# Kernel optimization log

Hardware: AMD Instinct MI355X
Metric: run time of the kernel (lower is better)

## Reference

```python
"""Hybrid bidirectional encoder layer (1 layer) with parallel head groups.

Inputs:
  x         (BATCH, SEQ, D_MODEL)   residual stream
  norm_w    (D_MODEL,)              pre-RMSNorm gain
  w_in      (D_MODEL, 4*CONV_WIDTH + 4*ATTN_WIDTH)  single combined input projection
  conv_w    (CONV_K, CONV_WIDTH)    depthwise centred width-3 convolution
  conv_b    (CONV_WIDTH,)           convolution bias
  q_norm_w  (HEAD_DIM,)             per-head query RMS gain (QK-norm)
  k_norm_w  (HEAD_DIM,)             per-head key RMS gain (QK-norm)
  rel_bias  (NUM_BUCKETS, ATTN_HEADS)  T5 relative-position bias table (shared by all layers)
  w_out     (MIX_WIDTH, D_MODEL)    single output projection over concatenated head groups
Output:
  (BATCH, SEQ, D_MODEL)
"""
import math
import jax, jax.numpy as jnp
from jax import lax

D_MODEL = 1024
BATCH = 2
SEQ = 16384
DEPTH = 1

MIX_WIDTH = D_MODEL
CONV_WIDTH = MIX_WIDTH // 2
ATTN_HEADS = 8
HEAD_DIM = (MIX_WIDTH - CONV_WIDTH) // ATTN_HEADS
ATTN_WIDTH = ATTN_HEADS * HEAD_DIM
CONV_K = 3
DILATED_CONFIGS = ((128, 1), (512, 4), (2048, 16))
Q_BLOCK = 128
NUM_BUCKETS = 32
MAX_DISTANCE = 1024
EPS = 1e-6
NEG = -1e30


def rmsnorm(x, w):
    xf = x.astype(jnp.float32)
    y = xf * lax.rsqrt(jnp.mean(xf * xf, axis=-1, keepdims=True) + EPS)
    return (y * w.astype(jnp.float32)).astype(x.dtype)


def t5_bucket(rel):
    """Bidirectional T5 bucket of rel = key_pos - query_pos (tokens), int32 -> int32 in [0, NUM_BUCKETS)."""
    half_b = NUM_BUCKETS // 2
    max_exact = half_b // 2
    ret = jnp.where(rel > 0, half_b, 0)
    n = jnp.abs(rel)
    nf = jnp.maximum(n, 1).astype(jnp.float32)
    large = max_exact + (jnp.log(nf / max_exact) / math.log(MAX_DISTANCE / max_exact)
                         * (half_b - max_exact)).astype(jnp.int32)
    large = jnp.minimum(large, half_b - 1)
    return ret + jnp.where(n < max_exact, n, large)


def dilated_window_attention(q, k, v, rel_bias, window, dilation):
    """Centred dilated sliding-window attention for one (window, dilation) pair.

    q, k, v: (b, s, nh, dh) (already QK-normed). Each query at i attends to i + dilation*j,
    j in [-window/(2*dilation), window/(2*dilation)]. Keys are gathered by stride: the
    sequence is split into `dilation` residue classes, each a contiguous sequence on which
    the pattern becomes a band of half-width `half`, swept in Q_BLOCK-query banded blocks.
    Returns output (b, s, nh, dh) float32 and log-sum-exp of the logits (b, s, nh).
    """
    b, s, nh, dh = q.shape
    half = window // (2 * dilation)
    length = s // dilation
    n_blk = -(-length // Q_BLOCK)
    padded = n_blk * Q_BLOCK
    kb_len = Q_BLOCK + 2 * half
    bd = b * dilation

    def to_residue(t):
        t = t.reshape(b, length, dilation, nh, dh)
        return t.transpose(0, 2, 3, 1, 4).reshape(bd, nh, length, dh)

    qr = jnp.pad(to_residue(q), ((0, 0), (0, 0), (0, padded - length), (0, 0)))
    qr = qr.reshape(bd, nh, n_blk, Q_BLOCK, dh)
    pad_kv = ((0, 0), (0, 0), (half, padded - length + half), (0, 0))
    kr = jnp.pad(to_residue(k), pad_kv)
    vr = jnp.pad(to_residue(v), pad_kv)

    key_idx = jnp.arange(n_blk)[:, None] * Q_BLOCK + jnp.arange(kb_len)[None, :]
    kblk = kr[:, :, key_idx]
    vblk = vr[:, :, key_idx]

    logits = jnp.einsum('bhnqd,bhnkd->bhnqk', qr, kblk,
                        preferred_element_type=jnp.float32) * (dh ** -0.5)

    rel = jnp.arange(kb_len)[None, :] - half - jnp.arange(Q_BLOCK)[:, None]
    band = jnp.abs(rel) <= half
    buckets = t5_bucket(jnp.clip(rel, -half, half) * dilation)
    bias = rel_bias[buckets].astype(jnp.float32).transpose(2, 0, 1)
    key_pos = key_idx - half
    key_ok = (key_pos >= 0) & (key_pos < length)
    mask = band[None, :, :] & key_ok[:, None, :]
    logits = jnp.where(mask[None, None], logits + bias[None, :, None], NEG)

    m = jnp.max(logits, axis=-1, keepdims=True)
    p = jnp.exp(logits - m)
    denom = jnp.sum(p, axis=-1, keepdims=True)
    o = jnp.einsum('bhnqk,bhnkd->bhnqd', p, vblk.astype(jnp.float32)) / denom
    lse = (m + jnp.log(denom))[..., 0]

    o = o.reshape(bd, nh, padded, dh)[:, :, :length]
    o = o.reshape(b, dilation, nh, length, dh).transpose(0, 3, 1, 2, 4).reshape(b, s, nh, dh)
    lse = lse.reshape(bd, nh, padded)[:, :, :length]
    lse = lse.reshape(b, dilation, nh, length).transpose(0, 3, 1, 2).reshape(b, s, nh)
    return o, lse


def short_gated_conv(u, gate_b, gate_c, conv_w, conv_b):
    """y = B * conv_w3(C * u), depthwise centred width-3 convolution. u: (b, s, CONV_WIDTH)."""
    pad = (CONV_K - 1) // 2
    z = lax.conv_general_dilated(gate_c * u, conv_w[:, None, :].astype(u.dtype),
                                 window_strides=(1,), padding=((pad, pad),),
                                 dimension_numbers=('NWC', 'WIO', 'NWC'),
                                 feature_group_count=CONV_WIDTH)
    return gate_b * (z + conv_b.astype(u.dtype))


def setup_inputs(seed: int = 0) -> dict:
    key = jax.random.key(seed)
    ks = jax.random.split(key, 9)
    proj_cols = 4 * CONV_WIDTH + 4 * ATTN_WIDTH
    x = jax.random.normal(ks[0], (BATCH, SEQ, D_MODEL), jnp.float32)
    norm_w = 1.0 + 0.05 * jax.random.normal(ks[1], (D_MODEL,), jnp.float32)
    w_in = jax.random.normal(ks[2], (D_MODEL, proj_cols), jnp.float32) * D_MODEL ** -0.5
    conv_w = jax.random.normal(ks[3], (CONV_K, CONV_WIDTH), jnp.float32) * CONV_K ** -0.5
    conv_b = 0.01 * jax.random.normal(ks[4], (CONV_WIDTH,), jnp.float32)
    q_norm_w = 1.0 + 0.05 * jax.random.normal(ks[5], (HEAD_DIM,), jnp.float32)
    k_norm_w = 1.0 + 0.05 * jax.random.normal(ks[6], (HEAD_DIM,), jnp.float32)
    rel_bias = 0.5 * jax.random.normal(ks[7], (NUM_BUCKETS, ATTN_HEADS), jnp.float32)
    w_out = jax.random.normal(ks[8], (MIX_WIDTH, D_MODEL), jnp.float32) * MIX_WIDTH ** -0.5
    return {"x": x, "norm_w": norm_w, "w_in": w_in, "conv_w": conv_w, "conv_b": conv_b,
            "q_norm_w": q_norm_w, "k_norm_w": k_norm_w, "rel_bias": rel_bias, "w_out": w_out}


def reference(x, norm_w, w_in, conv_w, conv_b, q_norm_w, k_norm_w, rel_bias, w_out):
    b, s, _ = x.shape
    for _layer in range(DEPTH):
        h = rmsnorm(x, norm_w)
        proj = jnp.einsum('bsd,de->bse', h, w_in)
        c, a = CONV_WIDTH, ATTN_WIDTH
        splits = [c, 2 * c, 3 * c, 4 * c, 4 * c + a, 4 * c + 2 * a, 4 * c + 3 * a]
        u, g_b, g_c, z_conv, q, k, v, z_attn = jnp.split(proj, splits, axis=-1)

        y_conv = short_gated_conv(u, g_b, g_c, conv_w, conv_b) * jax.nn.silu(z_conv)

        q = rmsnorm(q.reshape(b, s, ATTN_HEADS, HEAD_DIM), q_norm_w)
        k = rmsnorm(k.reshape(b, s, ATTN_HEADS, HEAD_DIM), k_norm_w)
        v = v.reshape(b, s, ATTN_HEADS, HEAD_DIM)
        outs, lses = [], []
        for window, dilation in DILATED_CONFIGS:
            o_i, lse_i = dilated_window_attention(q, k, v, rel_bias, window, dilation)
            outs.append(o_i)
            lses.append(lse_i)
        mix = jax.nn.softmax(jnp.stack(lses, axis=0), axis=0)
        o = jnp.einsum('gbsh,gbshd->bshd', mix, jnp.stack(outs, axis=0))
        y_attn = o.reshape(b, s, ATTN_WIDTH).astype(x.dtype) * jax.nn.silu(z_attn)

        y = jnp.concatenate([y_conv, y_attn], axis=-1)
        x = x + jnp.einsum('bse,ed->bsd', y, w_out)
    return x
```

## Files before the change

kernel.hip:

```cpp
#include <hip/hip_runtime.h>
#include <cstdio>
#include <cstdint>

#ifndef STAGE
#define STAGE 4
#endif

namespace pg8 {
#define PG8_LAS __attribute__((address_space(3)))
typedef unsigned short bf16_t;
typedef short bf16x8 __attribute__((ext_vector_type(8)));
typedef float f32x4 __attribute__((ext_vector_type(4)));
typedef unsigned u32x4 __attribute__((ext_vector_type(4)));
typedef unsigned u32x2 __attribute__((ext_vector_type(2)));
constexpr int BM = 256, BK = 64, HALF = 128, HTB = HALF * BK * 2, STAGE_BYTES = 8 * HTB, NXCD = 8, WGM = 8;

__host__ __device__ __forceinline__ int lds_byte(int r, int c) { const int st = (r >> 4) * 2 + (c >> 5), rr = r & 15, cc = c & 31, ob = rr * 64 + cc * 2; return st * 1024 + (ob ^ (((ob >> 9) & 1) << 5)); }
__host__ __device__ __forceinline__ void stage_rc(int b, int& R, int& C) { const int st = b / 1024, sb = b % 1024, swz = sb ^ (((sb >> 9) & 1) << 5); R = (st >> 1) * 16 + swz / 64; C = (st & 1) * 32 + (swz % 64) / 2; }

struct Unit { int pm, pn; };
struct Gemm { const bf16_t* A; const bf16_t* Bt; int M, N, K; };

struct StaticOrder {
    int nM, nN, nwg, G, c;
    __host__ __device__ void init(int M, int N, int G_, int c_) { nM = M / BM; nN = N / BM; nwg = nM * nN; G = G_; c = c_; }
    __host__ __device__ bool next(int i, Unit& u) const {
        const long L = (long)i * G + c; if (L >= nwg) return false;
        int wgid = (int)L; { const int q = nwg / NXCD, r = nwg % NXCD, xcd = wgid % NXCD, off = wgid / NXCD; wgid = (xcd < r ? xcd * (q + 1) : r * (q + 1) + (xcd - r) * q) + off; }
        const int nig = WGM * nN, gid = wgid / nig, fm = gid * WGM, gsz = (nM - fm) < WGM ? (nM - fm) : WGM;
        u.pm = fm + ((wgid % nig) % gsz); u.pn = (wgid % nig) / gsz; return true;
    }
};

__device__ __forceinline__ unsigned cvt_pk_bf16(float lo, float hi) { unsigned r; asm volatile("v_cvt_pk_bf16_f32 %0, %1, %2" : "=v"(r) : "v"(lo), "v"(hi)); return r; }
__device__ __forceinline__ float silu_f(float z) { return z * __builtin_amdgcn_rcpf(1.f + __builtin_amdgcn_exp2f(-1.4426950408889634f * z)); }

struct EpiProj {
    static constexpr bool PERM = false, AFTER_DRAIN = false;
    bf16_t *T, *G, *QKVZ; const float *qw, *kw;
    __device__ __forceinline__ void operator()(const f32x4 (&acc)[2][2][4][2], const Unit& u, int wr, int wc, int fr, int fq) const {
        const int row0 = u.pm * BM + wr * 64 + fr;
        if (u.pn < 8) {
            const int ch0 = 64 * u.pn + 16 * wc + 4 * fq;
#pragma unroll
            for (int ai = 0; ai < 2; ++ai)
#pragma unroll
                for (int m = 0; m < 4; ++m) {
                    const size_t off = (size_t)(row0 + ai * HALF + m * 16) * 512 + ch0;
                    const f32x4 uu = acc[ai][0][m][0], gb = acc[ai][0][m][1], gc = acc[ai][1][m][0], z = acc[ai][1][m][1];
                    f32x4 t = gc * uu, g;
#pragma unroll
                    for (int i = 0; i < 4; ++i) g[i] = gb[i] * silu_f(z[i]);
                    u32x2 tw, gw; tw.x = cvt_pk_bf16(t[0], t[1]); tw.y = cvt_pk_bf16(t[2], t[3]); gw.x = cvt_pk_bf16(g[0], g[1]); gw.y = cvt_pk_bf16(g[2], g[3]);
                    *(u32x2*)(T + off) = tw; *(u32x2*)(G + off) = gw;
                }
        } else {
            const int grp = (u.pn - 8) >> 1, head = 4 * ((u.pn - 8) & 1) + wc;
            bf16_t* dst = QKVZ + (size_t)grp * (size_t)(16u << 20);
            const int col0 = head * 64 + 8 * fq;
            f32x4 wv[2][2];
            if (grp < 2) { const float* w = grp == 0 ? qw : kw;
#pragma unroll
                for (int bj = 0; bj < 2; ++bj)
#pragma unroll
                    for (int n = 0; n < 2; ++n) wv[bj][n] = *(const f32x4*)(w + 32 * bj + 8 * fq + 4 * n); }
            const float sc = grp == 0 ? 0.125f * 1.4426950408889634f : 1.f;
#pragma unroll
            for (int ai = 0; ai < 2; ++ai)
#pragma unroll
                for (int m = 0; m < 4; ++m) {
                    f32x4 v[2][2];
#pragma unroll
                    for (int bj = 0; bj < 2; ++bj)
#pragma unroll
                        for (int n = 0; n < 2; ++n) v[bj][n] = acc[ai][bj][m][n];
                    if (grp < 2) {
                        float ss = 0.f;
#pragma unroll
                        for (int bj = 0; bj < 2; ++bj)
#pragma unroll
                            for (int n = 0; n < 2; ++n) ss += (v[bj][n][0] * v[bj][n][0] + v[bj][n][1] * v[bj][n][1]) + (v[bj][n][2] * v[bj][n][2] + v[bj][n][3] * v[bj][n][3]);
                        ss += __shfl_xor(ss, 16); ss += __shfl_xor(ss, 32);
                        const float rs = __builtin_amdgcn_rsqf(ss * (1.f / 64.f) + 1e-6f) * sc;
#pragma unroll
                        for (int bj = 0; bj < 2; ++bj)
#pragma unroll
                            for (int n = 0; n < 2; ++n) v[bj][n] = v[bj][n] * rs * wv[bj][n];
                    } else if (grp == 3) {
#pragma unroll
                        for (int bj = 0; bj < 2; ++bj)
#pragma unroll
                            for (int n = 0; n < 2; ++n)
#pragma unroll
                                for (int i = 0; i < 4; ++i) v[bj][n][i] = silu_f(v[bj][n][i]);
                    }
                    bf16_t* rowp = dst + (size_t)(row0 + ai * HALF + m * 16) * 512 + col0;
#pragma unroll
                    for (int bj = 0; bj < 2; ++bj) { u32x4 w; w.x = cvt_pk_bf16(v[bj][0][0], v[bj][0][1]); w.y = cvt_pk_bf16(v[bj][0][2], v[bj][0][3]); w.z = cvt_pk_bf16(v[bj][1][0], v[bj][1][1]); w.w = cvt_pk_bf16(v[bj][1][2], v[bj][1][3]);
                        *(u32x4*)(rowp + 32 * bj) = w; }
                }
        }
    }
};
struct EpiRes {
    static constexpr bool PERM = false, AFTER_DRAIN = false;
    const float* X; float* O; int ldc;
    __device__ __forceinline__ void operator()(const f32x4 (&acc)[2][2][4][2], const Unit& u, int wr, int wc, int fr, int fq) const {
        const int row0 = u.pm * BM + wr * 64 + fr, col0 = u.pn * BM + wc * 32 + 4 * fq;
#pragma unroll
        for (int ai = 0; ai < 2; ++ai)
#pragma unroll
            for (int m = 0; m < 4; ++m) { const size_t off = (size_t)(row0 + ai * HALF + m * 16) * ldc + col0;
#pragma unroll
                for (int bj = 0; bj < 2; ++bj)
#pragma unroll
                    for (int n = 0; n < 2; ++n) *(f32x4*)(O + off + bj * HALF + n * 16) = acc[ai][bj][m][n] + *(const f32x4*)(X + off + bj * HALF + n * 16); }
    }
};

template <class Epi, class Sched, bool ALIGN_EPI = false, bool SP2 = false>
__device__ __forceinline__ void gemm_phase(PG8_LAS unsigned char* lds, const Gemm g, const Sched& S, const Epi& E) {
    const int tid = threadIdx.x, wid = __builtin_amdgcn_readfirstlane(tid >> 6), lane = tid & 63, wr = wid >> 2, wc = wid & 3, fr = lane & 15, fq = lane >> 4;
    const int K = g.K, nt = K / BK;
    unsigned voffA[2], voffB[2];
#pragma unroll
    for (int i = 0; i < 2; ++i) { int R, C; stage_rc(tid * 16 + i * 8192, R, C);
        voffA[i] = (unsigned)(R * K + C) * 2u; voffB[i] = (unsigned)(R * K + C) * 2u; }
    const size_t kstep = (size_t)(BK * 2);
    const size_t hstep = (size_t)HALF * K * 2;
    const size_t tstep = 2 * hstep;
    const unsigned ldsw = (unsigned)wid * 1024u;
    const int aoff = lds_byte(wr * 64 + fr, fq * 8), boff = lds_byte(wc * 32 + fr, fq * 8);
#define PG8_SA(b, h) (((b) * 2 + (h)) * HTB)
#define PG8_SB(b, h) ((4 + (b) * 2 + (h)) * HTB)
#define PG8_STAGE(bufoff, gbase, voff) do { _Pragma("unroll") for (int _i = 0; _i < 2; ++_i) \
        __builtin_amdgcn_global_load_lds((const unsigned*)((const char*)(gbase) + (voff)[_i]), (PG8_LAS unsigned*)(lds + (bufoff) + ldsw + _i * 8192), 16, 0, 0); } while (0)
#define PG8_LDA(dst, b, h) do { _Pragma("unroll") for (int m = 0; m < 4; ++m) _Pragma("unroll") for (int k = 0; k < 2; ++k) dst[m][k] = *(const PG8_LAS bf16x8*)(lds + PG8_SA(b, h) + aoff + m * 2048 + k * 1024); } while (0)
#define PG8_LDB(dst, b, h) do { _Pragma("unroll") for (int n = 0; n < 2; ++n) _Pragma("unroll") for (int k = 0; k < 2; ++k) dst[n][k] = *(const PG8_LAS bf16x8*)(lds + PG8_SB(b, h) + boff + n * 2048 + k * 1024); } while (0)
#define PG8_MMA(ai, bj, At, Bt) do { __builtin_amdgcn_s_setprio(1); _Pragma("unroll") for (int m = 0; m < 4; ++m) _Pragma("unroll") for (int n = 0; n < 2; ++n) _Pragma("unroll") for (int k = 0; k < 2; ++k) \
        acc[ai][bj][m][n] = __builtin_amdgcn_mfma_f32_16x16x32_bf16(Bt[n][k], At[m][k], acc[ai][bj][m][n], 0, 0, 0); __builtin_amdgcn_s_setprio(0); } while (0)
#define PG8_WAIT_V(n) asm volatile("s_waitcnt vmcnt(" #n ")" ::: "memory")
#define PG8_WAIT_L(n) asm volatile("s_waitcnt lgkmcnt(" #n ")" ::: "memory")
#define PG8_BAR __builtin_amdgcn_s_barrier()
#define PG8_SCHED __builtin_amdgcn_sched_barrier(0)
    Unit cur, nxt; int ui = 0;
    if (!S.next(0, cur)) return;
    f32x4 acc[2][2][4][2];
#pragma unroll
    for (int a = 0; a < 2; ++a)
#pragma unroll
        for (int b = 0; b < 2; ++b)
#pragma unroll
            for (int m = 0; m < 4; ++m)
#pragma unroll
                for (int n = 0; n < 2; ++n) acc[a][b][m][n] = (f32x4){0.f, 0.f, 0.f, 0.f};
    bf16x8 At[4][2], B0[2][2], B1[2][2];
    const char* cA = (const char*)g.A + (size_t)cur.pm * tstep; const char* cB = (const char*)g.Bt + (size_t)cur.pn * tstep;
    if constexpr (SP2) {
        PG8_STAGE(PG8_SB(0, 0), cB, voffB); PG8_STAGE(PG8_SB(0, 1), cB + hstep, voffB); PG8_STAGE(PG8_SA(0, 0), cA, voffA); PG8_STAGE(PG8_SA(0, 1), cA + hstep, voffA);
        if (wr == 1) PG8_BAR;
        PG8_WAIT_V(2); PG8_BAR;
        PG8_STAGE(PG8_SB(1, 0), cB + kstep, voffB); PG8_STAGE(PG8_SA(1, 0), cA + kstep, voffA); PG8_STAGE(PG8_SB(1, 1), cB + hstep + kstep, voffB);
        PG8_WAIT_V(6); PG8_BAR;
    } else {
        PG8_STAGE(PG8_SB(0, 0), cB, voffB); PG8_STAGE(PG8_SA(0, 0), cA, voffA); PG8_STAGE(PG8_SB(0, 1), cB + hstep, voffB); PG8_STAGE(PG8_SA(0, 1), cA + hstep, voffA);
        if (wr == 1) PG8_BAR;
        PG8_WAIT_V(4); PG8_BAR;
        PG8_STAGE(PG8_SB(1, 0), cB + kstep, voffB); PG8_STAGE(PG8_SA(1, 0), cA + kstep, voffA); PG8_STAGE(PG8_SB(1, 1), cB + hstep + kstep, voffB);
        PG8_WAIT_V(6); PG8_BAR;
    }
    for (;;) {
        const bool has_next = S.next(ui + 1, nxt);
        const char* nA = has_next ? (const char*)g.A + (size_t)nxt.pm * tstep : cA; const char* nB = has_next ? (const char*)g.Bt + (size_t)nxt.pn * tstep : cB;
        for (int t = 0; t < nt; t += 2) {
            const bool last = (t == nt - 2);
            const char* a1 = cA + (size_t)(t + 1) * kstep;
            const char* a2 = last ? nA : cA + (size_t)(t + 2) * kstep; const char* b2 = last ? nB : cB + (size_t)(t + 2) * kstep;
            const char* a3 = a2 + kstep; const char* b3 = b2 + kstep;
            if constexpr (SP2) {
            PG8_LDB(B0, 0, 0); PG8_LDB(B1, 0, 1); PG8_SCHED; PG8_LDA(At, 0, 0); PG8_STAGE(PG8_SA(1, 1), a1 + hstep, voffA);
            PG8_WAIT_V(8); PG8_WAIT_L(0); PG8_BAR; PG8_MMA(0, 0, At, B0); PG8_MMA(0, 1, At, B1); PG8_BAR; PG8_SCHED;
            PG8_LDA(At, 0, 1); PG8_STAGE(PG8_SB(0, 0), b2, voffB); PG8_STAGE(PG8_SB(0, 1), b2 + hstep, voffB); PG8_STAGE(PG8_SA(0, 0), a2, voffA);
            PG8_WAIT_V(8); PG8_WAIT_L(0); PG8_BAR; PG8_MMA(1, 0, At, B0); PG8_MMA(1, 1, At, B1); PG8_BAR; PG8_SCHED;
            PG8_LDB(B0, 1, 0); PG8_LDB(B1, 1, 1); PG8_SCHED; PG8_LDA(At, 1, 0); PG8_STAGE(PG8_SA(0, 1), a2 + hstep, voffA);
            PG8_WAIT_V(8); PG8_WAIT_L(0); PG8_BAR; PG8_MMA(0, 0, At, B0); PG8_MMA(0, 1, At, B1); PG8_BAR; PG8_SCHED;
            PG8_LDA(At, 1, 1); PG8_STAGE(PG8_SB(1, 0), b3, voffB); PG8_STAGE(PG8_SB(1, 1), b3 + hstep, voffB); PG8_STAGE(PG8_SA(1, 0), a3, voffA);
            PG8_WAIT_V(8); PG8_WAIT_L(0); PG8_BAR; PG8_MMA(1, 0, At, B0); PG8_MMA(1, 1, At, B1); PG8_BAR; PG8_SCHED;
            } else {
            PG8_LDB(B0, 0, 0); PG8_SCHED; PG8_LDA(At, 0, 0); PG8_STAGE(PG8_SA(1, 1), a1 + hstep, voffA);
            PG8_WAIT_L(8); PG8_BAR; PG8_WAIT_L(0); PG8_MMA(0, 0, At, B0); PG8_BAR; PG8_SCHED;
            PG8_LDB(B1, 0, 1); PG8_STAGE(PG8_SB(0, 0), b2, voffB);
            PG8_BAR; PG8_WAIT_L(0); PG8_MMA(0, 1, At, B1); PG8_BAR;
            PG8_LDA(At, 0, 1); PG8_STAGE(PG8_SA(0, 0), a2, voffA);
            PG8_BAR; PG8_WAIT_L(0); PG8_MMA(1, 0, At, B0); PG8_BAR; PG8_SCHED;
            PG8_STAGE(PG8_SB(0, 1), b2 + hstep, voffB);
            PG8_WAIT_V(6); PG8_BAR; PG8_MMA(1, 1, At, B1); PG8_BAR;
            PG8_LDB(B0, 1, 0); PG8_SCHED; PG8_LDA(At, 1, 0); PG8_STAGE(PG8_SA(0, 1), a2 + hstep, voffA);
            PG8_WAIT_L(8); PG8_BAR; PG8_WAIT_L(0); PG8_MMA(0, 0, At, B0); PG8_BAR; PG8_SCHED;
            PG8_LDB(B1, 1, 1); PG8_STAGE(PG8_SB(1, 0), b3, voffB);
            PG8_BAR; PG8_WAIT_L(0); PG8_MMA(0, 1, At, B1); PG8_BAR;
            PG8_LDA(At, 1, 1); PG8_STAGE(PG8_SA(1, 0), a3, voffA);
            PG8_BAR; PG8_WAIT_L(0); PG8_MMA(1, 0, At, B0); PG8_BAR; PG8_SCHED;
            PG8_STAGE(PG8_SB(1, 1), b3 + hstep, voffB);
            PG8_WAIT_V(6); PG8_BAR; PG8_MMA(1, 1, At, B1); PG8_BAR;
            }
        }
        if constexpr (ALIGN_EPI) { if (wr == 0) PG8_BAR; }
        E(acc, cur, wr, wc, fr, fq);
        if (!has_next) break;
#pragma unroll
        for (int a = 0; a < 2; ++a)
#pragma unroll
            for (int b = 0; b < 2; ++b)
#pragma unroll
                for (int m = 0; m < 4; ++m)
#pragma unroll
                    for (int n = 0; n < 2; ++n) acc[a][b][m][n] = (f32x4){0.f, 0.f, 0.f, 0.f};
        cur = nxt; cA = nA; cB = nB; ++ui;
        if constexpr (ALIGN_EPI) { if (wr == 1) PG8_BAR; }
    }
    PG8_WAIT_V(0);
    if constexpr (!ALIGN_EPI) { if (wr == 0) PG8_BAR; }
    PG8_BAR;
#undef PG8_SA
#undef PG8_SB
#undef PG8_STAGE
#undef PG8_LDA
#undef PG8_LDB
#undef PG8_MMA
#undef PG8_WAIT_V
#undef PG8_WAIT_L
#undef PG8_BAR
#undef PG8_SCHED
}
}

constexpr int D_MODEL = 1024, BATCH = 2, SEQ = 16384, M = BATCH * SEQ, NPROJ = 4096, AW = 512, NHEAD = 8;
constexpr int NWAVES = 8;
constexpr size_t MiB = 1u << 20;
constexpr size_t WS_CTL = 0, CTL_ZERO_BYTES = 1 * MiB;
constexpr size_t WS_TBG = 1 * MiB;
constexpr size_t WS_WIN = 2 * MiB;
constexpr size_t WS_WOUT = 10 * MiB;
constexpr size_t WS_LP4 = 12 * MiB, WS_LP16 = 13 * MiB;
constexpr size_t WS_XN = 16 * MiB;
constexpr size_t WS_T = 80 * MiB, WS_G = 112 * MiB, WS_Q = 144 * MiB, WS_K = 176 * MiB, WS_V = 208 * MiB, WS_ZG = 240 * MiB;
constexpr size_t WS_OP4 = 272 * MiB, WS_OP16 = 304 * MiB;
constexpr size_t WS_Y = 336 * MiB;
constexpr size_t WS_END = 400 * MiB;
constexpr int CW_BAR = 4096;

constexpr int RING_OFF = 0, RING_BYTES = 131072;
constexpr int LDSCTL_OFF = 146432, MISC_OFF = LDSCTL_OFF + 320;
constexpr int LDS_BYTES = 147456;

#define GAS __attribute__((address_space(1)))
#define LAS __attribute__((address_space(3)))
typedef unsigned short bf16;
typedef unsigned v4u __attribute__((ext_vector_type(4)));
typedef float f32x4 __attribute__((ext_vector_type(4)));
typedef float f32x16 __attribute__((ext_vector_type(16)));
typedef short bf16x8 __attribute__((ext_vector_type(8)));
typedef short s16x4 __attribute__((ext_vector_type(4)));
typedef GAS unsigned gu32;
#define RLX_AGENT __ATOMIC_RELAXED, __HIP_MEMORY_SCOPE_AGENT
#define LDS_WAIT() asm volatile("s_waitcnt lgkmcnt(0)" ::: "memory")
__device__ __forceinline__ unsigned f2bf(float f) { unsigned u = __builtin_bit_cast(unsigned, f); return (u + 0x7fffu + ((u >> 16) & 1u)) >> 16; }
__device__ __forceinline__ unsigned pk2(float lo, float hi) { return f2bf(lo) | (f2bf(hi) << 16); }
__device__ __forceinline__ float bf2f(unsigned short b) { return __builtin_bit_cast(float, (unsigned)b << 16); }
__device__ __forceinline__ float bflo(unsigned w) { return __builtin_bit_cast(float, w << 16); }
__device__ __forceinline__ float bfhi(unsigned w) { return __builtin_bit_cast(float, w & 0xffff0000u); }

#define XB_TMO      128
#define XB_XCNT(j)  (256  + 64 * (j))
#define XB_XSUB(j)  (1280 + 64 * (j))
#define XB_XGEN(j)  (2304 + 64 * (j))
#define XB_TOP      3328
#define XB_TOPGEN   3392
#define XCD_BAR_WORDS 3456
#define XB_SPIN_CAP (1u << 18)
__device__ __forceinline__ unsigned xb_ld(unsigned* p)              { return __hip_atomic_load(p, __ATOMIC_RELAXED, __HIP_MEMORY_SCOPE_AGENT); }
__device__ __forceinline__ unsigned xb_add(unsigned* p, unsigned v) { return __hip_atomic_fetch_add(p, v, __ATOMIC_RELAXED, __HIP_MEMORY_SCOPE_AGENT); }
__device__ __forceinline__ unsigned xb_xcc_id() { return (unsigned)__builtin_amdgcn_s_getreg((3 << 11) | 20) & 0xFu; }
#define XB_SPIN(cond, bar) do { unsigned _sp = 0; while (cond) { __builtin_amdgcn_s_sleep(1); \
    if ((++_sp & 255u) == 0u) { if (xb_ld(&(bar)[XB_TMO])) break; if (_sp > XB_SPIN_CAP) { atomicAdd(&(bar)[XB_TMO], 1u); break; } } } } while (0)
struct XcdBarrier { unsigned* bar; unsigned x; volatile LAS unsigned* st; };
__device__ __forceinline__ XcdBarrier xcd_barrier_post(unsigned* bar, volatile LAS unsigned* st) {
    XcdBarrier b; b.bar = bar; b.x = xb_xcc_id(); b.st = st;
    if (threadIdx.x == 0) (void)xb_add(&bar[XB_XCNT(b.x)], 1u);
    return b;
}
__device__ __forceinline__ void xcd_barrier_complete(unsigned* bar, unsigned x, unsigned& nloc, unsigned& nx) {
    const unsigned G = gridDim.x * gridDim.y * gridDim.z;
    unsigned sum, cnt, mine, sp = 0u;
    for (;;) {
        sum = 0u; cnt = 0u; mine = 0u;
#pragma unroll
        for (unsigned j = 0; j < 16; ++j) { const unsigned c = xb_ld(&bar[XB_XCNT(j)]); sum += c; cnt += (c > 0u) ? 1u : 0u; mine = (j == x) ? c : mine; }
        if (sum == G) break;
        __builtin_amdgcn_s_sleep(1);
        if ((++sp & 255u) == 0u) { if (xb_ld(&bar[XB_TMO])) break; if (sp > XB_SPIN_CAP) { atomicAdd(&bar[XB_TMO], 1u); break; } }
    }
    nloc = mine > 0u ? mine : 1u; nx = cnt > 0u ? cnt : 1u;
}
__device__ __forceinline__ void xcd_barrier(const XcdBarrier& b) {
    asm volatile("s_waitcnt vmcnt(0)" ::: "memory");
    __syncthreads();
    if (threadIdx.x == 0) {
        unsigned* bar = b.bar;
        __builtin_amdgcn_s_waitcnt(0);
        unsigned nloc = b.st[0], nx = b.st[1];
        if (nloc == 0u) { xcd_barrier_complete(bar, b.x, nloc, nx); b.st[0] = nloc; b.st[1] = nx; }
        const unsigned old = xb_add(&bar[XB_XSUB(b.x)], 1u);
        const unsigned gen = old / nloc;
        if (old + 1u == (gen + 1u) * nloc) {
            __builtin_amdgcn_fence(__ATOMIC_RELEASE, "agent");
            asm volatile("s_waitcnt vmcnt(0)" ::: "memory");
            const unsigned og = xb_add(&bar[XB_TOP], 1u);
            const unsigned tg = og / nx;
            if (og + 1u == (tg + 1u) * nx) xb_add(&bar[XB_TOPGEN], 1u);
            else XB_SPIN(xb_ld(&bar[XB_TOPGEN]) == tg, bar);
            __builtin_amdgcn_fence(__ATOMIC_ACQUIRE, "agent");
            xb_add(&bar[XB_XGEN(b.x)], 1u);
            asm volatile("s_waitcnt vmcnt(0)" ::: "memory");
        } else {
            XB_SPIN(xb_ld(&bar[XB_XGEN(b.x)]) == gen, bar);
            __builtin_amdgcn_fence(__ATOMIC_ACQUIRE, "agent");
            asm volatile("s_waitcnt vmcnt(0)" ::: "memory");
        }
    }
    __syncthreads();
}

struct Frame {
    LAS unsigned char* lds;
    volatile LAS unsigned* MISC;
    gu32* ctl;
    int tid, lane, wave, vcu, G;
    const float *x, *norm_w, *w_in, *conv_w, *conv_b, *qw, *kw, *rel_bias, *w_out; float* out;
    bf16 *WinT, *WoutT, *XN, *T, *Gt, *Q, *K, *V, *ZG, *OP4, *OP16, *Y;
    float *TBG, *LP4, *LP16;
};
__device__ __forceinline__ float wave_sum(float v) {
#pragma unroll
    for (int o = 1; o < 64; o <<= 1) v += __shfl_xor(v, o);
    return v;
}
__device__ __forceinline__ float wave_max(float v) {
#pragma unroll
    for (int o = 1; o < 64; o <<= 1) v = fmaxf(v, __shfl_xor(v, o));
    return v;
}
__device__ __forceinline__ int win_row(int L) {
    int pn, wc, bj, n, fq, reg;
    if (L < 2048) { const int which = L >> 9, ch = L & 511; pn = ch >> 6; wc = (ch >> 4) & 3; fq = (ch >> 2) & 3; reg = ch & 3; bj = which >> 1; n = which & 1; }
    else { const int Lp = L - 2048, grp = Lp >> 9, head = (Lp >> 6) & 7, e = Lp & 63; pn = 8 + 2 * grp + (head >> 2); wc = head & 3; bj = e >> 5; fq = (e >> 3) & 3; n = (e >> 2) & 1; reg = e & 3; }
    return pn * 256 + 128 * bj + 32 * wc + 16 * n + 4 * fq + reg;
}
template <bool PERMUTE>
__device__ __forceinline__ void p0_transpose_item(const float* W, int K, int N, bf16* WT, LAS float* scr, int item, int lane) {
    const int nblk = N / 32, kb = item / nblk, nb = item % nblk, k0 = 64 * kb, n0 = 32 * nb;
#pragma unroll 8
    for (int i = 0; i < 32; ++i) { const int kk = 2 * i + (lane >> 5); scr[kk * 33 + (lane & 31)] = W[(size_t)(k0 + kk) * N + n0 + (lane & 31)]; }
    LDS_WAIT(); asm volatile("" ::: "memory");
    const int c = lane & 7;
#pragma unroll
    for (int j = 0; j < 4; ++j) { const int n = (lane >> 3) + 8 * j; const LAS float* s = scr + (8 * c) * 33 + n;
        v4u o; o.x = pk2(s[0 * 33], s[1 * 33]); o.y = pk2(s[2 * 33], s[3 * 33]); o.z = pk2(s[4 * 33], s[5 * 33]); o.w = pk2(s[6 * 33], s[7 * 33]);
        const int dr = PERMUTE ? win_row(n0 + n) : (n0 + n);
        *(GAS v4u*)(WT + (size_t)dr * K + k0 + 8 * c) = o; }
    LDS_WAIT(); asm volatile("" ::: "memory");
}
__device__ __forceinline__ int t5_bucket(int rel) {
    const int n = rel < 0 ? -rel : rel; int b = rel > 0 ? 16 : 0;
    if (n < 8) return b + n;
    int large = 8 + (int)(logf((float)n / 8.f) / logf(128.f) * 8.f);
    if (large > 15) large = 15;
    return b + large;
}
__device__ __forceinline__ void p0_prologue(Frame& F) {
    LAS float* scr = (LAS float*)(F.lds + RING_OFF + F.wave * 16384);
    const int gw = F.vcu * NWAVES + F.wave, NGW = F.G * NWAVES;
    constexpr int I_IN = (D_MODEL / 64) * (NPROJ / 32), I_OUT = (D_MODEL / 64) * (D_MODEL / 32);
    for (int it = gw; it < I_IN + I_OUT; it += NGW) {
        if (it < I_IN) p0_transpose_item<true>(F.w_in, D_MODEL, NPROJ, F.WinT, scr, it, F.lane);
        else p0_transpose_item<false>(F.w_out, D_MODEL, D_MODEL, F.WoutT, scr, it - I_IN, F.lane);
    }
    f32x4 nw[4];
#pragma unroll
    for (int j = 0; j < 4; ++j) nw[j] = ((const f32x4*)F.norm_w)[F.lane + 64 * j];
    for (int m = gw; m < M; m += NGW) {
        const GAS f32x4* xr = (const GAS f32x4*)(F.x + (size_t)m * D_MODEL) + F.lane;
        f32x4 v[4]; float s = 0.f;
#pragma unroll
        for (int j = 0; j < 4; ++j) { v[j] = xr[64 * j]; s += (v[j].x * v[j].x + v[j].y * v[j].y) + (v[j].z * v[j].z + v[j].w * v[j].w); }
        const float rstd = 1.f / sqrtf(wave_sum(s) * (1.f / D_MODEL) + 1e-6f);
        GAS unsigned long long* o8 = (GAS unsigned long long*)(F.XN + (size_t)m * D_MODEL) + F.lane;
#pragma unroll
        for (int j = 0; j < 4; ++j) { const f32x4 y = v[j] * rstd * nw[j]; o8[64 * j] = (unsigned long long)pk2(y.x, y.y) | ((unsigned long long)pk2(y.z, y.w) << 32); }
    }
    if (blockIdx.x == 0) {
        const float mq = wave_max(fabsf(F.qw[F.lane])), mk = wave_max(fabsf(F.kw[F.lane]));
        float mb = 0.f;
#pragma unroll
        for (int j = 0; j < 4; ++j) mb = fmaxf(mb, fabsf(F.rel_bias[F.lane + 64 * j]));
        mb = wave_max(mb);
        const float M2 = (8.f * mq * mk + mb) * 1.4426950408889634f;
        for (int i = F.tid; i < 3 * 8 * 192; i += NWAVES * 64) {
            const int jp = i % 192, h = (i / 192) & 7, c = i / (192 * 8), j = jp - 32;
            const int dil = c == 0 ? 1 : (c == 1 ? 4 : 16);
            float v = -1e30f;
            if (j >= 0 && j <= 128) v = F.rel_bias[t5_bucket((j - 64) * dil) * 8 + h] * 1.4426950408889634f - M2;
            F.TBG[i] = v;
        }
    }
}

__device__ __forceinline__ int crow(int r, int hi) { return (r & 3) + 8 * (r >> 2) + 4 * hi; }
__device__ __forceinline__ unsigned cvtpk_s(float lo, float hi) { typedef float f2 __attribute__((ext_vector_type(2))); typedef __bf16 b2 __attribute__((ext_vector_type(2))); f2 v = {lo, hi}; b2 b = __builtin_convertvector(v, b2); return __builtin_bit_cast(unsigned, b); }
typedef short v4i16_t __attribute__((ext_vector_type(4)));
__device__ __forceinline__ s16x4 vtr(LAS const unsigned char* p) { return __builtin_bit_cast(s16x4, __builtin_amdgcn_ds_read_tr16_b64_v4i16((LAS v4i16_t*)p)); }

constexpr int AT_TILE = 8448, AT_KCH = 528, AT_VOFF = 4224, AT_VPC = 1056, AT_NT = 12;
constexpr int AT_OST = AT_NT * AT_TILE;
constexpr int AT_TBL = AT_OST + NWAVES * 4096;
constexpr int AT_LW = AT_TBL + 768;
static_assert(AT_LW + NWAVES * 128 <= LDSCTL_OFF, "attention LDS map");
struct TaskD { int dil, L, i0, hq, c, h, tok0; };
template <bool FINAL>
__device__ __forceinline__ TaskD task_decode(int t) {
    TaskD D;
    if (FINAL) { D.c = 0; D.dil = 1; D.L = SEQ; D.i0 = (t & 511) * 32; D.h = (t >> 9) & 7; D.tok0 = (t >> 12) * SEQ; }
    else { const int c = 1 + (t >> 13), u = t & 8191; D.c = c; D.h = (u >> 9) & 7; const int b = u >> 12; int sb, r;
        if (c == 1) { sb = u & 127; r = (u >> 7) & 3; D.dil = 4; D.L = SEQ / 4; } else { sb = u & 31; r = (u >> 5) & 15; D.dil = 16; D.L = SEQ / 16; }
        D.i0 = sb * 32; D.tok0 = b * SEQ + r; }
    D.hq = D.h * 64;
    return D;
}
#define AT_BAR() do { asm volatile("s_waitcnt lgkmcnt(0)" ::: "memory"); __builtin_amdgcn_s_barrier(); asm volatile("" ::: "memory"); } while (0)
template <bool FINAL>
__device__ __forceinline__ void attn_units(Frame& F, int u0, int u1) {
    if (u0 >= u1) return;
    const int lane = F.lane, w = F.wave, r32 = lane & 31, hi = lane >> 5;
    LAS unsigned char* L0 = F.lds;
    LAS unsigned short* stgb = (LAS unsigned short*)(F.lds + AT_OST + w * 4096);
    LAS float* tbl = (LAS float*)(F.lds + AT_TBL);
    LAS float* lw = (LAS float*)(F.lds + AT_LW) + w * 32;
    const int vaddr = AT_VOFF + ((lane >> 4) & 1) * 32 + (lane & 3) * 8 + (4 * hi + ((lane & 15) >> 2)) * 64;
    const bool isV = w >= 4; const int srow = 8 * (w & 3) + (lane >> 3), sch = lane & 7;
    const int sdst = isV ? (AT_VOFF + (sch >> 2) * (2 * AT_VPC) + (srow >> 4) * AT_VPC + (srow & 15) * 64 + (sch & 3) * 16) : (sch * AT_KCH + srow * 16);
    const bf16* ssrc = isV ? F.V : F.K;
    bf16x8 st[AT_NT], qn[4], qr[4];
#define STAGE_LOAD(D_) do { _Pragma("unroll") for (int t_ = 0; t_ < AT_NT; ++t_) { int key_ = (D_).i0 - 64 + 32 * t_ + srow; key_ = key_ < 0 ? 0 : (key_ > (D_).L - 1 ? (D_).L - 1 : key_); \
        st[t_] = *(const bf16x8*)(ssrc + (unsigned)(((D_).tok0 + (D_).dil * key_) * AW + (D_).hq + sch * 8)); } } while (0)
#define LOADQN(D_) do { const unsigned qo_ = (unsigned)(((D_).tok0 + (D_).dil * ((D_).i0 + 32 * w + r32)) * AW + (D_).hq + hi * 8); \
        _Pragma("unroll") for (int d0 = 0; d0 < 4; ++d0) qn[d0] = *(const bf16x8*)(F.Q + qo_ + d0 * 16); } while (0)
#define CHUNK(kc) do { const LAS unsigned char* tb_ = L0 + (w + (kc)) * AT_TILE; const int k0_ = i0w - 64 + 32 * (kc); \
        f32x16 a_; { const LAS float* tp_ = tbl + (32 + 32 * (kc) + 4 * hi - r32); \
            _Pragma("unroll") for (int rr = 0; rr < 16; ++rr) a_[rr] = tp_[(rr & 3) + 8 * (rr >> 2)]; } \
        if (k0_ < 0 || k0_ + 32 > D.L) { _Pragma("unroll") for (int rr = 0; rr < 16; ++rr) { const int key_ = k0_ + crow(rr, hi); if (key_ < 0 || key_ >= D.L) a_[rr] = -1e30f; } } \
        _Pragma("unroll") for (int d0 = 0; d0 < 4; ++d0) { const bf16x8 kf_ = *(const LAS bf16x8*)(tb_ + (2 * d0 + hi) * AT_KCH + r32 * 16); \
            a_ = __builtin_amdgcn_mfma_f32_32x32x16_bf16(kf_, qr[d0], a_, 0, 0, 0); } \
        _Pragma("unroll") for (int rr = 0; rr < 16; ++rr) { a_[rr] = __builtin_amdgcn_exp2f(a_[rr]); lsum += a_[rr]; } \
        v4u pw0_, pw1_; pw0_.x = cvtpk_s(a_[0], a_[1]); pw0_.y = cvtpk_s(a_[2], a_[3]); pw0_.z = cvtpk_s(a_[4], a_[5]); pw0_.w = cvtpk_s(a_[6], a_[7]); \
        pw1_.x = cvtpk_s(a_[8], a_[9]); pw1_.y = cvtpk_s(a_[10], a_[11]); pw1_.z = cvtpk_s(a_[12], a_[13]); pw1_.w = cvtpk_s(a_[14], a_[15]); \
        const LAS unsigned char* vb_ = tb_ + vaddr; \
        { s16x4 l0 = vtr(vb_), h0 = vtr(vb_ + 512), l1 = vtr(vb_ + AT_VPC), h1 = vtr(vb_ + AT_VPC + 512); \
          o0 = __builtin_amdgcn_mfma_f32_32x32x16_bf16(__builtin_bit_cast(bf16x8, pw0_), (bf16x8){l0[0], l0[1], l0[2], l0[3], h0[0], h0[1], h0[2], h0[3]}, o0, 0, 0, 0); \
          o0 = __builtin_amdgcn_mfma_f32_32x32x16_bf16(__builtin_bit_cast(bf16x8, pw1_), (bf16x8){l1[0], l1[1], l1[2], l1[3], h1[0], h1[1], h1[2], h1[3]}, o0, 0, 0, 0); } \
        { s16x4 l2 = vtr(vb_ + 2 * AT_VPC), h2 = vtr(vb_ + 2 * AT_VPC + 512), l3 = vtr(vb_ + 3 * AT_VPC), h3 = vtr(vb_ + 3 * AT_VPC + 512); \
          o1 = __builtin_amdgcn_mfma_f32_32x32x16_bf16(__builtin_bit_cast(bf16x8, pw0_), (bf16x8){l2[0], l2[1], l2[2], l2[3], h2[0], h2[1], h2[2], h2[3]}, o1, 0, 0, 0); \
          o1 = __builtin_amdgcn_mfma_f32_32x32x16_bf16(__builtin_bit_cast(bf16x8, pw1_), (bf16x8){l3[0], l3[1], l3[2], l3[3], h3[0], h3[1], h3[2], h3[3]}, o1, 0, 0, 0); } } while (0)
    TaskD D = task_decode<FINAL>(8 * u0);
    STAGE_LOAD(D); LOADQN(D);
    int tb_ch = -1;
    for (int u = u0; u < u1; ++u) {
        const TaskD Dn = task_decode<FINAL>(8 * (u + 1 < u1 ? u + 1 : u));
        AT_BAR();
#pragma unroll
        for (int t_ = 0; t_ < AT_NT; ++t_) *(LAS bf16x8*)(L0 + t_ * AT_TILE + sdst) = st[t_];
        if (tb_ch != D.c * 8 + D.h) { tb_ch = D.c * 8 + D.h; if (F.tid < 192) tbl[F.tid] = F.TBG[tb_ch * 192 + F.tid]; }
#pragma unroll
        for (int d0 = 0; d0 < 4; ++d0) qr[d0] = qn[d0];
        AT_BAR();
        STAGE_LOAD(Dn); LOADQN(Dn);
        const int i0w = D.i0 + 32 * w;
        v4u p4[4], p16[4], zg[4]; float l4[4], l16[4];
#define FIN_LOAD(i) do { const int row = (i) * 8 + (lane >> 3), ch = lane & 7; const unsigned tok = (unsigned)(D.tok0 + i0w + row); const unsigned eo = tok * AW + D.hq + ch * 8; \
            p4[i] = *(const v4u*)(F.OP4 + eo); p16[i] = *(const v4u*)(F.OP16 + eo); zg[i] = *(const v4u*)(F.ZG + eo); l4[i] = F.LP4[tok * 8 + D.h]; l16[i] = F.LP16[tok * 8 + D.h]; } while (0)
        if (FINAL) { FIN_LOAD(0); }
        f32x16 o0 = {}, o1 = {}; float lsum = 0.f;
        CHUNK(0); CHUNK(1); CHUNK(2); CHUNK(3); CHUNK(4);
        lsum += __shfl_xor(lsum, 32);
#pragma unroll
        for (int rr = 0; rr < 16; rr += 2) {
            const unsigned a01 = cvtpk_s(o0[rr], o0[rr + 1]), b01 = cvtpk_s(o1[rr], o1[rr + 1]);
            const int q0 = crow(rr, hi), q1 = crow(rr + 1, hi);
            stgb[q0 * 64 + r32] = (unsigned short)(a01 & 0xffffu); stgb[q1 * 64 + r32] = (unsigned short)(a01 >> 16);
            stgb[q0 * 64 + 32 + r32] = (unsigned short)(b01 & 0xffffu); stgb[q1 * 64 + 32 + r32] = (unsigned short)(b01 >> 16);
        }
        if (FINAL) { if (hi == 0) lw[r32] = lsum; FIN_LOAD(1); FIN_LOAD(2); FIN_LOAD(3); }
        else { if (hi == 0) { float* lp = F.LP4 + (size_t)(D.c - 1) * (size_t)(256u << 10) + (unsigned)((D.tok0 + D.dil * (i0w + r32)) * 8 + D.h); *lp = lsum; } }
#pragma unroll
        for (int i = 0; i < 4; ++i) {
            const int row = i * 8 + (lane >> 3), ch = lane & 7;
            const unsigned tok = (unsigned)(D.tok0 + D.dil * (i0w + row));
            const v4u ov = *(const LAS v4u*)(stgb + row * 64 + ch * 8);
            if (!FINAL) {
                *(v4u*)(F.OP4 + (size_t)(D.c - 1) * (size_t)(16u << 20) + (tok * AW + D.hq + ch * 8)) = ov;
            } else {
                const float inv = 1.f / (lw[row] + l4[i] + l16[i]);
                float y[8];
                y[0] = (bflo(ov.x) + bflo(p4[i].x) + bflo(p16[i].x)) * inv * bflo(zg[i].x); y[1] = (bfhi(ov.x) + bfhi(p4[i].x) + bfhi(p16[i].x)) * inv * bfhi(zg[i].x);
                y[2] = (bflo(ov.y) + bflo(p4[i].y) + bflo(p16[i].y)) * inv * bflo(zg[i].y); y[3] = (bfhi(ov.y) + bfhi(p4[i].y) + bfhi(p16[i].y)) * inv * bfhi(zg[i].y);
                y[4] = (bflo(ov.z) + bflo(p4[i].z) + bflo(p16[i].z)) * inv * bflo(zg[i].z); y[5] = (bfhi(ov.z) + bfhi(p4[i].z) + bfhi(p16[i].z)) * inv * bfhi(zg[i].z);
                y[6] = (bflo(ov.w) + bflo(p4[i].w) + bflo(p16[i].w)) * inv * bflo(zg[i].w); y[7] = (bfhi(ov.w) + bfhi(p4[i].w) + bfhi(p16[i].w)) * inv * bfhi(zg[i].w);
                v4u wv; wv.x = cvtpk_s(y[0], y[1]); wv.y = cvtpk_s(y[2], y[3]); wv.z = cvtpk_s(y[4], y[5]); wv.w = cvtpk_s(y[6], y[7]);
                *(v4u*)(F.Y + (tok * D_MODEL + 512 + D.hq + ch * 8)) = wv;
            }
        }
        D = Dn;
    }
    AT_BAR();
#undef STAGE_LOAD
#undef LOADQN
#undef CHUNK
#undef FIN_LOAD
}
template <int NB>
__device__ __forceinline__ void conv_batch(Frame& F, int s0, int lane, const float (&w0)[8], const float (&w1)[8], const float (&w2)[8], const float (&cb)[8]) {
    const v4u zero = {0u, 0u, 0u, 0u};
    v4u tr[NB + 2], g[NB];
#pragma unroll
    for (int j = 0; j < NB + 2; ++j) { const int s = s0 - 1 + j; const bool ok = (j == 0) ? (s0 % SEQ != 0) : ((j == NB + 1) ? ((s0 + NB) % SEQ != 0) : true);
        tr[j] = zero; if (ok) tr[j] = *(const v4u*)(F.T + (size_t)s * AW + 8 * lane); }
#pragma unroll
    for (int j = 0; j < NB; ++j) g[j] = *(const v4u*)(F.Gt + (size_t)(s0 + j) * AW + 8 * lane);
#pragma unroll
    for (int j = 0; j < NB; ++j) {
        const v4u tp = tr[j], tc = tr[j + 1], tn = tr[j + 2], gg = g[j];
        float y[8];
#define CV(i, P, C, N, GG, sel) y[i] = sel(GG) * (w0[i] * sel(P) + w1[i] * sel(C) + w2[i] * sel(N) + cb[i])
        CV(0, tp.x, tc.x, tn.x, gg.x, bflo); CV(1, tp.x, tc.x, tn.x, gg.x, bfhi); CV(2, tp.y, tc.y, tn.y, gg.y, bflo); CV(3, tp.y, tc.y, tn.y, gg.y, bfhi);
        CV(4, tp.z, tc.z, tn.z, gg.z, bflo); CV(5, tp.z, tc.z, tn.z, gg.z, bfhi); CV(6, tp.w, tc.w, tn.w, gg.w, bflo); CV(7, tp.w, tc.w, tn.w, gg.w, bfhi);
#undef CV
        v4u w; w.x = cvtpk_s(y[0], y[1]); w.y = cvtpk_s(y[2], y[3]); w.z = cvtpk_s(y[4], y[5]); w.w = cvtpk_s(y[6], y[7]);
        *(v4u*)(F.Y + (size_t)(s0 + j) * D_MODEL + 8 * lane) = w;
    }
}
__device__ __forceinline__ void conv_rows(Frame& F, int s0, int s1, int lane) {
    float w0[8], w1[8], w2[8], cb[8];
#pragma unroll
    for (int i = 0; i < 8; ++i) { w0[i] = F.conv_w[8 * lane + i]; w1[i] = F.conv_w[512 + 8 * lane + i]; w2[i] = F.conv_w[1024 + 8 * lane + i]; cb[i] = F.conv_b[8 * lane + i]; }
    int s = s0;
    for (; s + 8 <= s1; s += 8) conv_batch<8>(F, s, lane, w0, w1, w2, cb);
    for (; s < s1; ++s) conv_batch<1>(F, s, lane, w0, w1, w2, cb);
}
__device__ __forceinline__ void attn_pass_a(Frame& F) {
    constexpr int NU = 2048;
    const int per = (NU + F.G - 1) / F.G;
    const int u0 = F.vcu * per, u1 = (u0 + per < NU) ? u0 + per : NU;
    attn_units<false>(F, u0, u1);
    const int gw = F.vcu * NWAVES + F.wave, NGW = F.G * NWAVES;
    const int rper = (M + NGW - 1) / NGW;
    const int s0 = gw * rper, s1 = (s0 + rper < M) ? s0 + rper : M;
    if (s0 < M) conv_rows(F, s0, s1, F.lane);
}
__device__ __forceinline__ void attn_pass_b(Frame& F) {
    constexpr int NU = 1024;
    const int per = (NU + F.G - 1) / F.G;
    const int u0 = F.vcu * per, u1 = (u0 + per < NU) ? u0 + per : NU;
    attn_units<true>(F, u0, u1);
}

struct Args { const float* in[9]; float* out; unsigned char* ws; int ph_lo, ph_hi; };
__global__ void __launch_bounds__(NWAVES * 64, 2) mega(Args args) {
    extern __shared__ __attribute__((aligned(16))) unsigned char lds[];
    Frame F;
    F.lds = (LAS unsigned char*)lds;
    F.MISC = (volatile LAS unsigned*)(F.lds + MISC_OFF);
    F.tid = threadIdx.x; F.lane = F.tid & 63; F.wave = __builtin_amdgcn_readfirstlane(F.tid >> 6);
    F.G = gridDim.x; { const int bx = blockIdx.x; F.vcu = (F.G % 8 == 0) ? (bx % 8) * (F.G / 8) + bx / 8 : bx; }
    unsigned char* ws = args.ws;
    F.ctl = (gu32*)(ws + WS_CTL);
    F.x = args.in[0]; F.norm_w = args.in[1]; F.w_in = args.in[2]; F.conv_w = args.in[3]; F.conv_b = args.in[4]; F.qw = args.in[5]; F.kw = args.in[6]; F.rel_bias = args.in[7]; F.w_out = args.in[8];
    F.out = args.out;
    F.WinT = (bf16*)(ws + WS_WIN); F.WoutT = (bf16*)(ws + WS_WOUT); F.XN = (bf16*)(ws + WS_XN);
    F.T = (bf16*)(ws + WS_T); F.Gt = (bf16*)(ws + WS_G); F.Q = (bf16*)(ws + WS_Q); F.K = (bf16*)(ws + WS_K); F.V = (bf16*)(ws + WS_V); F.ZG = (bf16*)(ws + WS_ZG);
    F.OP4 = (bf16*)(ws + WS_OP4); F.OP16 = (bf16*)(ws + WS_OP16); F.Y = (bf16*)(ws + WS_Y);
    F.TBG = (float*)(ws + WS_TBG); F.LP4 = (float*)(ws + WS_LP4); F.LP16 = (float*)(ws + WS_LP16);
    for (int u = F.tid; u < (LDS_BYTES - LDSCTL_OFF) / 4; u += NWAVES * 64) ((LAS unsigned*)(F.lds + LDSCTL_OFF))[u] = 0u;
    __syncthreads();
    const int lo = args.ph_lo, hi = args.ph_hi;
    const bool multi = (hi - lo) > 1;
    XcdBarrier bar; bar.bar = (unsigned*)(F.ctl + CW_BAR); bar.x = 0; bar.st = nullptr;
    if (multi) bar = xcd_barrier_post((unsigned*)(F.ctl + CW_BAR), F.MISC + 8);
#define IN(k) (lo <= (k) && (k) < hi)
#define BOTH(k) (IN(k) && IN((k) + 1))
    if (IN(0)) { p0_prologue(F); if (BOTH(0)) xcd_barrier(bar); }
    if (IN(1)) {
        pg8::Gemm g{F.XN, F.WinT, M, NPROJ, D_MODEL}; pg8::StaticOrder S; S.init(M, NPROJ, F.G, (int)blockIdx.x);
        pg8::EpiProj E{F.T, F.Gt, F.Q, F.qw, F.kw};
        pg8::gemm_phase<pg8::EpiProj, pg8::StaticOrder, true, true>(F.lds + RING_OFF, g, S, E);
        if (BOTH(1)) xcd_barrier(bar);
    }
    if (IN(2)) { attn_pass_a(F); if (BOTH(2)) xcd_barrier(bar); }
    if (IN(3)) { attn_pass_b(F); if (BOTH(3)) xcd_barrier(bar); }
    if (IN(4)) {
        pg8::Gemm g{F.Y, F.WoutT, M, D_MODEL, D_MODEL}; pg8::StaticOrder S; S.init(M, D_MODEL, F.G, (int)blockIdx.x);
        pg8::EpiRes E{F.x, F.out, D_MODEL};
        pg8::gemm_phase<pg8::EpiRes, pg8::StaticOrder, true, true>(F.lds + RING_OFF, g, S, E);
    }
#undef IN
#undef BOTH
}

namespace naive {
__global__ void __launch_bounds__(256) k_conv(const bf16* T, const bf16* G, const float* conv_w, const float* conv_b, bf16* Y) {
    const int i = blockIdx.x * 256 + threadIdx.x;
    const int s = i >> 9, c = i & 511;
    if (s >= M) return;
    const float t1 = bf2f(T[(size_t)s * AW + c]);
    const float t0 = (s % SEQ == 0) ? 0.f : bf2f(T[(size_t)(s - 1) * AW + c]);
    const float t2 = (s % SEQ == SEQ - 1) ? 0.f : bf2f(T[(size_t)(s + 1) * AW + c]);
    const float z = conv_w[c] * t0 + conv_w[512 + c] * t1 + conv_w[1024 + c] * t2 + conv_b[c];
    Y[(size_t)s * D_MODEL + c] = (bf16)f2bf(bf2f(G[(size_t)s * AW + c]) * z);
}
__global__ void __launch_bounds__(64) k_attn(const bf16* Q, const bf16* K, const bf16* V, const bf16* ZG, const float* TBG, bf16* Y) {
    __shared__ float qs[64];
    __shared__ float ps[3 * 129];
    __shared__ int toks[3 * 129];
    const int lane = threadIdx.x, h = blockIdx.x & 7, tok = blockIdx.x >> 3, b = tok / SEQ, s = tok % SEQ;
    qs[lane] = bf2f(Q[(size_t)tok * AW + h * 64 + lane]);
    __syncthreads();
    for (int c = 0; c < 3; ++c) {
        const int d = c == 0 ? 1 : (c == 1 ? 4 : 16);
        for (int j = lane; j < 129; j += 64) {
            const int tk = s + (j - 64) * d;
            float lg = -1e30f; int tkv = -1;
            if (tk >= 0 && tk < SEQ) {
                const bf16* kr = K + ((size_t)b * SEQ + tk) * AW + h * 64;
                float dot = 0.f;
                for (int e = 0; e < 64; ++e) dot = fmaf(qs[e], bf2f(kr[e]), dot);
                lg = dot + TBG[(c * 8 + h) * 192 + 32 + j];
                tkv = b * SEQ + tk;
            }
            ps[c * 129 + j] = lg; toks[c * 129 + j] = tkv;
        }
    }
    __syncthreads();
    float lsum = 0.f;
    for (int j = lane; j < 387; j += 64) { const float p = toks[j] >= 0 ? exp2f(ps[j]) : 0.f; ps[j] = p; lsum += p; }
    lsum = wave_sum(lsum);
    __syncthreads();
    float o = 0.f;
    for (int j = 0; j < 387; ++j) { const int tk = toks[j]; if (tk >= 0) o = fmaf(ps[j], bf2f(V[(size_t)tk * AW + h * 64 + lane]), o); }
    Y[(size_t)tok * D_MODEL + 512 + h * 64 + lane] = (bf16)f2bf((o / lsum) * bf2f(ZG[(size_t)tok * AW + h * 64 + lane]));
}
__global__ void __launch_bounds__(256) k_gemm2(const bf16* A, const float* B, const float* X, float* C) {
    __shared__ float As[16][132];
    __shared__ float Bs[16][132];
    const int t = threadIdx.x, m0 = blockIdx.y * 128, n0 = blockIdx.x * 128;
    const int ar = t >> 1, ak = (t & 1) * 8, bk = t >> 4, bn = (t & 15) * 8, ty = t >> 4, tx = t & 15;
    float acc[8][8];
#pragma unroll
    for (int i = 0; i < 8; ++i)
#pragma unroll
        for (int j = 0; j < 8; ++j) acc[i][j] = 0.f;
    for (int k0 = 0; k0 < 1024; k0 += 16) {
        const v4u a = *(const v4u*)(A + (size_t)(m0 + ar) * 1024 + k0 + ak);
        const float av[8] = {bflo(a.x), bfhi(a.x), bflo(a.y), bfhi(a.y), bflo(a.z), bfhi(a.z), bflo(a.w), bfhi(a.w)};
        const float4 b0 = *(const float4*)(B + (size_t)(k0 + bk) * 1024 + n0 + bn);
        const float4 b1 = *(const float4*)(B + (size_t)(k0 + bk) * 1024 + n0 + bn + 4);
        __syncthreads();
#pragma unroll
        for (int i = 0; i < 8; ++i) As[ak + i][ar] = av[i];
        *(float4*)&Bs[bk][bn] = b0; *(float4*)&Bs[bk][bn + 4] = b1;
        __syncthreads();
#pragma unroll
        for (int k = 0; k < 16; ++k) {
            float a8[8], b8[8];
#pragma unroll
            for (int i = 0; i < 8; ++i) a8[i] = As[k][ty * 8 + i];
#pragma unroll
            for (int j = 0; j < 8; ++j) b8[j] = Bs[k][tx * 8 + j];
#pragma unroll
            for (int i = 0; i < 8; ++i)
#pragma unroll
                for (int j = 0; j < 8; ++j) acc[i][j] = fmaf(a8[i], b8[j], acc[i][j]);
        }
    }
#pragma unroll
    for (int i = 0; i < 8; ++i) { const size_t row = (size_t)(m0 + ty * 8 + i);
#pragma unroll
        for (int j = 0; j < 8; ++j) C[row * 1024 + n0 + tx * 8 + j] = acc[i][j] + X[row * 1024 + n0 + tx * 8 + j]; }
}
}

extern "C" void kernel_launch(void* const* d_in, const int* in_sizes, int n_in, void* d_out, int out_size, void* d_ws, size_t ws_size, hipStream_t stream) {
    static int grid = 0;
    if (grid == 0) {
        if (n_in != 9 || in_sizes[0] != M * D_MODEL || out_size != M * D_MODEL || ws_size < WS_END) { fprintf(stderr, "kernel_launch: unexpected shapes (n_in %d, in0 %d, out %d, ws %zu)\n", n_in, n_in > 0 ? in_sizes[0] : -1, out_size, ws_size); grid = -1; return; }
        int dev = 0, cus = 0, per_cu = 0;
        if (hipGetDevice(&dev) != hipSuccess || hipDeviceGetAttribute(&cus, hipDeviceAttributeMultiprocessorCount, dev) != hipSuccess) { grid = -1; return; }
        if (hipFuncSetAttribute((const void*)mega, hipFuncAttributeMaxDynamicSharedMemorySize, LDS_BYTES) != hipSuccess) { fprintf(stderr, "kernel_launch: hipFuncSetAttribute failed\n"); grid = -1; return; }
        if (hipOccupancyMaxActiveBlocksPerMultiprocessor(&per_cu, (const void*)mega, NWAVES * 64, LDS_BYTES) != hipSuccess || per_cu < 1) { fprintf(stderr, "kernel_launch: occupancy query says %d blocks per CU\n", per_cu); (void)hipGetLastError(); grid = -1; return; }
        grid = cus;
    }
    if (grid < 0) return;
    (void)hipMemsetAsync((char*)d_ws + WS_CTL, 0, CTL_ZERO_BYTES, stream);
    Args a{};
    for (int i = 0; i < 9; ++i) a.in[i] = (const float*)d_in[i];
    a.out = (float*)d_out; a.ws = (unsigned char*)d_ws;
    unsigned char* ws = (unsigned char*)d_ws;
#if STAGE == 4
    a.ph_lo = 0; a.ph_hi = 5;
    hipLaunchKernelGGL(mega, dim3(grid), dim3(NWAVES * 64), LDS_BYTES, stream, a);
#else
    const int nper = (STAGE == 3) ? 5 : 2;
    for (int p = 0; p < nper; ++p) { a.ph_lo = p; a.ph_hi = p + 1; hipLaunchKernelGGL(mega, dim3(grid), dim3(NWAVES * 64), LDS_BYTES, stream, a); }
#if STAGE <= 2
    naive::k_conv<<<M * 512 / 256, 256, 0, stream>>>((const bf16*)(ws + WS_T), (const bf16*)(ws + WS_G), (const float*)d_in[3], (const float*)d_in[4], (bf16*)(ws + WS_Y));
    naive::k_attn<<<M * 8, 64, 0, stream>>>((const bf16*)(ws + WS_Q), (const bf16*)(ws + WS_K), (const bf16*)(ws + WS_V), (const bf16*)(ws + WS_ZG), (const float*)(ws + WS_TBG), (bf16*)(ws + WS_Y));
#if STAGE == 1
    naive::k_gemm2<<<dim3(8, M / 128), 256, 0, stream>>>((const bf16*)(ws + WS_Y), (const float*)d_in[8], (const float*)d_in[0], (float*)d_out);
#else
    a.ph_lo = 4; a.ph_hi = 5; hipLaunchKernelGGL(mega, dim3(grid), dim3(NWAVES * 64), LDS_BYTES, stream, a);
#endif
#endif
#endif
}
```

Baseline: 530.0 us.

## Fuse short conv into projection epilogue and fix attention unit mapping per CU

The depthwise width-3 conv is now computed inside the input-projection GEMM epilogue. Neighbour rows come from lane shuffles and a small LDS exchange, and the result is written straight into Y instead of round-tripping T and G through global memory. Tile-boundary rows are saved to small float side buffers and finished in a later fixup pass. Attention work units are statically mapped to CU ids with a hard 256-CU requirement, conv weights and QK-norm gains are staged in LDS, and the naive fallback kernels and a probe launch option are added or removed. The changes add epilogue barriers and register pressure, and the kernel no longer runs on devices without exactly 256 CUs.

```diff
diff --git a/kernel.hip b/kernel.hip
--- a/kernel.hip
+++ b/kernel.hip
@@ -2,6 +2,9 @@
 #include <cstdio>
 #include <cstdint>
 
+#ifndef PROBE_PHASE
+#define PROBE_PHASE -1
+#endif
 #ifndef STAGE
 #define STAGE 4
 #endif
@@ -37,33 +40,57 @@
 
 struct EpiProj {
     static constexpr bool PERM = false, AFTER_DRAIN = false;
-    bf16_t *T, *G, *QKVZ; const float *qw, *kw;
+    bf16_t *Y, *QKVZ; float *SBT, *SBG; PG8_LAS unsigned char* xl;
     __device__ __forceinline__ void operator()(const f32x4 (&acc)[2][2][4][2], const Unit& u, int wr, int wc, int fr, int fq) const {
         const int row0 = u.pm * BM + wr * 64 + fr;
         if (u.pn < 8) {
-            const int ch0 = 64 * u.pn + 16 * wc + 4 * fq;
+            const int lane = fr + 16 * fq, chl = 16 * wc + 4 * fq, ch0 = 64 * u.pn + chl;
+            PG8_LAS float* X = (PG8_LAS float*)xl;
+            const PG8_LAS float* CWl = (const PG8_LAS float*)(xl + 2048);
+            f32x4 t[2][4], g[2][4];
 #pragma unroll
             for (int ai = 0; ai < 2; ++ai)
 #pragma unroll
                 for (int m = 0; m < 4; ++m) {
-                    const size_t off = (size_t)(row0 + ai * HALF + m * 16) * 512 + ch0;
                     const f32x4 uu = acc[ai][0][m][0], gb = acc[ai][0][m][1], gc = acc[ai][1][m][0], z = acc[ai][1][m][1];
-                    f32x4 t = gc * uu, g;
-#pragma unroll
-                    for (int i = 0; i < 4; ++i) g[i] = gb[i] * silu_f(z[i]);
-                    u32x2 tw, gw; tw.x = cvt_pk_bf16(t[0], t[1]); tw.y = cvt_pk_bf16(t[2], t[3]); gw.x = cvt_pk_bf16(g[0], g[1]); gw.y = cvt_pk_bf16(g[2], g[3]);
-                    *(u32x2*)(T + off) = tw; *(u32x2*)(G + off) = gw;
+                    t[ai][m] = gc * uu;
+#pragma unroll
+                    for (int i = 0; i < 4; ++i) g[ai][m][i] = gb[i] * silu_f(z[i]);
                 }
+#pragma unroll
+            for (int ai = 0; ai < 2; ++ai) { const int grpi = 2 * ai + wr;
+                if (fr == 0) *(PG8_LAS f32x4*)(X + (grpi * 2 + 0) * 64 + chl) = t[ai][0];
+                if (fr == 15) *(PG8_LAS f32x4*)(X + (grpi * 2 + 1) * 64 + chl) = t[ai][3]; }
+            if (wr == 0 && fr < 2) { *(f32x4*)(SBT + ((size_t)(u.pm * 4 + fr) * 512 + ch0)) = t[0][0]; if (fr == 0) *(f32x4*)(SBG + ((size_t)(u.pm * 2 + 0) * 512 + ch0)) = g[0][0]; }
+            if (wr == 1 && fr >= 14) { *(f32x4*)(SBT + ((size_t)(u.pm * 4 + fr - 12) * 512 + ch0)) = t[1][3]; if (fr == 15) *(f32x4*)(SBG + ((size_t)(u.pm * 2 + 1) * 512 + ch0)) = g[1][3]; }
+            asm volatile("s_waitcnt lgkmcnt(0)" ::: "memory"); __builtin_amdgcn_s_barrier(); asm volatile("" ::: "memory");
+            const f32x4 w0 = *(const PG8_LAS f32x4*)(CWl + ch0), w1 = *(const PG8_LAS f32x4*)(CWl + 512 + ch0), w2 = *(const PG8_LAS f32x4*)(CWl + 1024 + ch0), cb = *(const PG8_LAS f32x4*)(CWl + 1536 + ch0);
+            const int lprev = (lane & 48) | ((lane - 1) & 15), lnext = (lane & 48) | ((lane + 1) & 15);
+#pragma unroll
+            for (int ai = 0; ai < 2; ++ai) { const int grpi = 2 * ai + wr;
+                const f32x4 xprev = *(const PG8_LAS f32x4*)(X + (((grpi + 3) & 3) * 2 + 1) * 64 + chl), xnext = *(const PG8_LAS f32x4*)(X + (((grpi + 1) & 3) * 2 + 0) * 64 + chl);
+#pragma unroll
+                for (int m = 0; m < 4; ++m) {
+                    const f32x4 ps = m > 0 ? t[ai][m - 1] : xprev, ns = m < 3 ? t[ai][m + 1] : xnext, tc = t[ai][m];
+                    f32x4 tp, tn;
+#pragma unroll
+                    for (int i = 0; i < 4; ++i) { tp[i] = __shfl(fr == 15 ? ps[i] : tc[i], lprev); tn[i] = __shfl(fr == 0 ? ns[i] : tc[i], lnext); }
+                    const f32x4 y = g[ai][m] * (w0 * tp + w1 * tc + w2 * tn + cb);
+                    const int rt = 128 * ai + 64 * wr + 16 * m + fr;
+                    u32x2 yw; yw.x = cvt_pk_bf16(y[0], y[1]); yw.y = cvt_pk_bf16(y[2], y[3]);
+                    if (rt != 0 && rt != 255) *(u32x2*)(Y + (size_t)(u.pm * BM + rt) * 1024 + ch0) = yw;
+                }
+            }
         } else {
             const int grp = (u.pn - 8) >> 1, head = 4 * ((u.pn - 8) & 1) + wc;
             bf16_t* dst = QKVZ + (size_t)grp * (size_t)(16u << 20);
             const int col0 = head * 64 + 8 * fq;
             f32x4 wv[2][2];
-            if (grp < 2) { const float* w = grp == 0 ? qw : kw;
+            if (grp < 2) { const PG8_LAS float* w = (const PG8_LAS float*)(xl + 10240) + 64 * grp;
 #pragma unroll
                 for (int bj = 0; bj < 2; ++bj)
 #pragma unroll
-                    for (int n = 0; n < 2; ++n) wv[bj][n] = *(const f32x4*)(w + 32 * bj + 8 * fq + 4 * n); }
+                    for (int n = 0; n < 2; ++n) wv[bj][n] = *(const PG8_LAS f32x4*)(w + 32 * bj + 8 * fq + 4 * n); }
             const float sc = grp == 0 ? 0.125f * 1.4426950408889634f : 1.f;
 #pragma unroll
             for (int ai = 0; ai < 2; ++ai)
@@ -244,7 +271,8 @@
 constexpr size_t WS_WOUT = 10 * MiB;
 constexpr size_t WS_LP4 = 12 * MiB, WS_LP16 = 13 * MiB;
 constexpr size_t WS_XN = 16 * MiB;
-constexpr size_t WS_T = 80 * MiB, WS_G = 112 * MiB, WS_Q = 144 * MiB, WS_K = 176 * MiB, WS_V = 208 * MiB, WS_ZG = 240 * MiB;
+constexpr size_t WS_SBT = 80 * MiB, WS_SBG = 82 * MiB;
+constexpr size_t WS_Q = 144 * MiB, WS_K = 176 * MiB, WS_V = 208 * MiB, WS_ZG = 240 * MiB;
 constexpr size_t WS_OP4 = 272 * MiB, WS_OP16 = 304 * MiB;
 constexpr size_t WS_Y = 336 * MiB;
 constexpr size_t WS_END = 400 * MiB;
@@ -253,6 +281,8 @@
 constexpr int RING_OFF = 0, RING_BYTES = 131072;
 constexpr int LDSCTL_OFF = 146432, MISC_OFF = LDSCTL_OFF + 320;
 constexpr int LDS_BYTES = 147456;
+constexpr int XL_OFF = 131072;
+static_assert(XL_OFF + 10752 <= LDSCTL_OFF, "LDS map");
 
 #define GAS __attribute__((address_space(1)))
 #define LAS __attribute__((address_space(3)))
@@ -338,8 +368,8 @@
     gu32* ctl;
     int tid, lane, wave, vcu, G;
     const float *x, *norm_w, *w_in, *conv_w, *conv_b, *qw, *kw, *rel_bias, *w_out; float* out;
-    bf16 *WinT, *WoutT, *XN, *T, *Gt, *Q, *K, *V, *ZG, *OP4, *OP16, *Y;
-    float *TBG, *LP4, *LP16;
+    bf16 *WinT, *WoutT, *XN, *Q, *K, *V, *ZG, *OP4, *OP16, *Y;
+    float *TBG, *LP4, *LP16, *SBT, *SBG;
 };
 __device__ __forceinline__ float wave_sum(float v) {
 #pragma unroll
@@ -428,19 +458,19 @@
 static_assert(AT_LW + NWAVES * 128 <= LDSCTL_OFF, "attention LDS map");
 struct TaskD { int dil, L, i0, hq, c, h, tok0; };
 template <bool FINAL>
-__device__ __forceinline__ TaskD task_decode(int t) {
-    TaskD D;
-    if (FINAL) { D.c = 0; D.dil = 1; D.L = SEQ; D.i0 = (t & 511) * 32; D.h = (t >> 9) & 7; D.tok0 = (t >> 12) * SEQ; }
-    else { const int c = 1 + (t >> 13), u = t & 8191; D.c = c; D.h = (u >> 9) & 7; const int b = u >> 12; int sb, r;
-        if (c == 1) { sb = u & 127; r = (u >> 7) & 3; D.dil = 4; D.L = SEQ / 4; } else { sb = u & 31; r = (u >> 5) & 15; D.dil = 16; D.L = SEQ / 16; }
-        D.i0 = sb * 32; D.tok0 = b * SEQ + r; }
-    D.hq = D.h * 64;
+__device__ __forceinline__ TaskD unit_decode(int vcu, int i) {
+    TaskD D; const int x = vcu >> 5, j = vcu & 31;
+    int pair, r, blk;
+    if (FINAL) { pair = 2 * x + (i >> 1); r = 0; blk = 2 * j + (i & 1); D.c = 0; D.dil = 1; D.L = SEQ; }
+    else { pair = 2 * x + (i >> 2); const int k = i & 3;
+        if (j < 16) { D.c = 1; D.dil = 4; D.L = SEQ / 4; r = j >> 2; blk = 4 * (j & 3) + k; } else { D.c = 2; D.dil = 16; D.L = SEQ / 16; r = j - 16; blk = k; } }
+    D.h = pair & 7; D.hq = D.h * 64; D.tok0 = (pair >> 3) * SEQ + r; D.i0 = blk * 256;
     return D;
 }
 #define AT_BAR() do { asm volatile("s_waitcnt lgkmcnt(0)" ::: "memory"); __builtin_amdgcn_s_barrier(); asm volatile("" ::: "memory"); } while (0)
 template <bool FINAL>
-__device__ __forceinline__ void attn_units(Frame& F, int u0, int u1) {
-    if (u0 >= u1) return;
+__device__ __forceinline__ void attn_units(Frame& F) {
+    constexpr int u0 = 0, u1 = FINAL ? 4 : 8;
     const int lane = F.lane, w = F.wave, r32 = lane & 31, hi = lane >> 5;
     LAS unsigned char* L0 = F.lds;
     LAS unsigned short* stgb = (LAS unsigned short*)(F.lds + AT_OST + w * 4096);
@@ -471,11 +501,11 @@
         { s16x4 l2 = vtr(vb_ + 2 * AT_VPC), h2 = vtr(vb_ + 2 * AT_VPC + 512), l3 = vtr(vb_ + 3 * AT_VPC), h3 = vtr(vb_ + 3 * AT_VPC + 512); \
           o1 = __builtin_amdgcn_mfma_f32_32x32x16_bf16(__builtin_bit_cast(bf16x8, pw0_), (bf16x8){l2[0], l2[1], l2[2], l2[3], h2[0], h2[1], h2[2], h2[3]}, o1, 0, 0, 0); \
           o1 = __builtin_amdgcn_mfma_f32_32x32x16_bf16(__builtin_bit_cast(bf16x8, pw1_), (bf16x8){l3[0], l3[1], l3[2], l3[3], h3[0], h3[1], h3[2], h3[3]}, o1, 0, 0, 0); } } while (0)
-    TaskD D = task_decode<FINAL>(8 * u0);
+    TaskD D = unit_decode<FINAL>(F.vcu, u0);
     STAGE_LOAD(D); LOADQN(D);
     int tb_ch = -1;
     for (int u = u0; u < u1; ++u) {
-        const TaskD Dn = task_decode<FINAL>(8 * (u + 1 < u1 ? u + 1 : u));
+        const TaskD Dn = unit_decode<FINAL>(F.vcu, u + 1 < u1 ? u + 1 : u);
         AT_BAR();
 #pragma unroll
         for (int t_ = 0; t_ < AT_NT; ++t_) *(LAS bf16x8*)(L0 + t_ * AT_TILE + sdst) = st[t_];
@@ -527,50 +557,29 @@
 #undef CHUNK
 #undef FIN_LOAD
 }
-template <int NB>
-__device__ __forceinline__ void conv_batch(Frame& F, int s0, int lane, const float (&w0)[8], const float (&w1)[8], const float (&w2)[8], const float (&cb)[8]) {
-    const v4u zero = {0u, 0u, 0u, 0u};
-    v4u tr[NB + 2], g[NB];
-#pragma unroll
-    for (int j = 0; j < NB + 2; ++j) { const int s = s0 - 1 + j; const bool ok = (j == 0) ? (s0 % SEQ != 0) : ((j == NB + 1) ? ((s0 + NB) % SEQ != 0) : true);
-        tr[j] = zero; if (ok) tr[j] = *(const v4u*)(F.T + (size_t)s * AW + 8 * lane); }
-#pragma unroll
-    for (int j = 0; j < NB; ++j) g[j] = *(const v4u*)(F.Gt + (size_t)(s0 + j) * AW + 8 * lane);
-#pragma unroll
-    for (int j = 0; j < NB; ++j) {
-        const v4u tp = tr[j], tc = tr[j + 1], tn = tr[j + 2], gg = g[j];
-        float y[8];
-#define CV(i, P, C, N, GG, sel) y[i] = sel(GG) * (w0[i] * sel(P) + w1[i] * sel(C) + w2[i] * sel(N) + cb[i])
-        CV(0, tp.x, tc.x, tn.x, gg.x, bflo); CV(1, tp.x, tc.x, tn.x, gg.x, bfhi); CV(2, tp.y, tc.y, tn.y, gg.y, bflo); CV(3, tp.y, tc.y, tn.y, gg.y, bfhi);
-        CV(4, tp.z, tc.z, tn.z, gg.z, bflo); CV(5, tp.z, tc.z, tn.z, gg.z, bfhi); CV(6, tp.w, tc.w, tn.w, gg.w, bflo); CV(7, tp.w, tc.w, tn.w, gg.w, bfhi);
-#undef CV
-        v4u w; w.x = cvtpk_s(y[0], y[1]); w.y = cvtpk_s(y[2], y[3]); w.z = cvtpk_s(y[4], y[5]); w.w = cvtpk_s(y[6], y[7]);
-        *(v4u*)(F.Y + (size_t)(s0 + j) * D_MODEL + 8 * lane) = w;
-    }
-}
-__device__ __forceinline__ void conv_rows(Frame& F, int s0, int s1, int lane) {
-    float w0[8], w1[8], w2[8], cb[8];
-#pragma unroll
-    for (int i = 0; i < 8; ++i) { w0[i] = F.conv_w[8 * lane + i]; w1[i] = F.conv_w[512 + 8 * lane + i]; w2[i] = F.conv_w[1024 + 8 * lane + i]; cb[i] = F.conv_b[8 * lane + i]; }
-    int s = s0;
-    for (; s + 8 <= s1; s += 8) conv_batch<8>(F, s, lane, w0, w1, w2, cb);
-    for (; s < s1; ++s) conv_batch<1>(F, s, lane, w0, w1, w2, cb);
+__device__ __forceinline__ void conv_fixup_row(Frame& F, int idx, int lane) {
+    const int pm = idx >> 1, last = idx & 1;
+    const float* tcp = F.SBT + (size_t)(pm * 4 + (last ? 3 : 0)) * 512 + 8 * lane;
+    const bool hasp = last || (pm % (SEQ / 256) != 0), hasn = !last || (pm % (SEQ / 256) != SEQ / 256 - 1);
+    const float* tpp = last ? F.SBT + (size_t)(pm * 4 + 2) * 512 + 8 * lane : F.SBT + (size_t)((hasp ? pm - 1 : pm) * 4 + 3) * 512 + 8 * lane;
+    const float* tnp = last ? F.SBT + (size_t)((hasn ? pm + 1 : pm) * 4 + 0) * 512 + 8 * lane : F.SBT + (size_t)(pm * 4 + 1) * 512 + 8 * lane;
+    const float* gp = F.SBG + (size_t)(pm * 2 + last) * 512 + 8 * lane;
+    float y[8];
+#pragma unroll
+    for (int i = 0; i < 8; ++i) {
+        const float tp = hasp ? tpp[i] : 0.f, tn = hasn ? tnp[i] : 0.f;
+        y[i] = gp[i] * (F.conv_w[8 * lane + i] * tp + F.conv_w[512 + 8 * lane + i] * tcp[i] + F.conv_w[1024 + 8 * lane + i] * tn + F.conv_b[8 * lane + i]);
+    }
+    v4u w; w.x = cvtpk_s(y[0], y[1]); w.y = cvtpk_s(y[2], y[3]); w.z = cvtpk_s(y[4], y[5]); w.w = cvtpk_s(y[6], y[7]);
+    *(v4u*)(F.Y + (size_t)(pm * 256 + (last ? 255 : 0)) * D_MODEL + 8 * lane) = w;
 }
 __device__ __forceinline__ void attn_pass_a(Frame& F) {
-    constexpr int NU = 2048;
-    const int per = (NU + F.G - 1) / F.G;
-    const int u0 = F.vcu * per, u1 = (u0 + per < NU) ? u0 + per : NU;
-    attn_units<false>(F, u0, u1);
+    attn_units<false>(F);
     const int gw = F.vcu * NWAVES + F.wave, NGW = F.G * NWAVES;
-    const int rper = (M + NGW - 1) / NGW;
-    const int s0 = gw * rper, s1 = (s0 + rper < M) ? s0 + rper : M;
-    if (s0 < M) conv_rows(F, s0, s1, F.lane);
+    for (int idx = gw; idx < 2 * (M / 256); idx += NGW) conv_fixup_row(F, idx, F.lane);
 }
 __device__ __forceinline__ void attn_pass_b(Frame& F) {
-    constexpr int NU = 1024;
-    const int per = (NU + F.G - 1) / F.G;
-    const int u0 = F.vcu * per, u1 = (u0 + per < NU) ? u0 + per : NU;
-    attn_units<true>(F, u0, u1);
+    attn_units<true>(F);
 }
 
 struct Args { const float* in[9]; float* out; unsigned char* ws; int ph_lo, ph_hi; };
@@ -586,7 +595,7 @@
     F.x = args.in[0]; F.norm_w = args.in[1]; F.w_in = args.in[2]; F.conv_w = args.in[3]; F.conv_b = args.in[4]; F.qw = args.in[5]; F.kw = args.in[6]; F.rel_bias = args.in[7]; F.w_out = args.in[8];
     F.out = args.out;
     F.WinT = (bf16*)(ws + WS_WIN); F.WoutT = (bf16*)(ws + WS_WOUT); F.XN = (bf16*)(ws + WS_XN);
-    F.T = (bf16*)(ws + WS_T); F.Gt = (bf16*)(ws + WS_G); F.Q = (bf16*)(ws + WS_Q); F.K = (bf16*)(ws + WS_K); F.V = (bf16*)(ws + WS_V); F.ZG = (bf16*)(ws + WS_ZG);
+    F.SBT = (float*)(ws + WS_SBT); F.SBG = (float*)(ws + WS_SBG); F.Q = (bf16*)(ws + WS_Q); F.K = (bf16*)(ws + WS_K); F.V = (bf16*)(ws + WS_V); F.ZG = (bf16*)(ws + WS_ZG);
     F.OP4 = (bf16*)(ws + WS_OP4); F.OP16 = (bf16*)(ws + WS_OP16); F.Y = (bf16*)(ws + WS_Y);
     F.TBG = (float*)(ws + WS_TBG); F.LP4 = (float*)(ws + WS_LP4); F.LP16 = (float*)(ws + WS_LP16);
     for (int u = F.tid; u < (LDS_BYTES - LDSCTL_OFF) / 4; u += NWAVES * 64) ((LAS unsigned*)(F.lds + LDSCTL_OFF))[u] = 0u;
@@ -600,7 +609,11 @@
     if (IN(0)) { p0_prologue(F); if (BOTH(0)) xcd_barrier(bar); }
     if (IN(1)) {
         pg8::Gemm g{F.XN, F.WinT, M, NPROJ, D_MODEL}; pg8::StaticOrder S; S.init(M, NPROJ, F.G, (int)blockIdx.x);
-        pg8::EpiProj E{F.T, F.Gt, F.Q, F.qw, F.kw};
+        { LAS float* cwl = (LAS float*)(F.lds + XL_OFF + 2048);
+          for (int i = F.tid; i < 2048; i += NWAVES * 64) cwl[i] = i < 1536 ? F.conv_w[i] : F.conv_b[i - 1536];
+          if (F.tid < 128) cwl[2048 + F.tid] = F.tid < 64 ? F.qw[F.tid] : F.kw[F.tid - 64];
+          __syncthreads(); }
+        pg8::EpiProj E{F.Y, F.Q, F.SBT, F.SBG, F.lds + XL_OFF};
         pg8::gemm_phase<pg8::EpiProj, pg8::StaticOrder, true, true>(F.lds + RING_OFF, g, S, E);
         if (BOTH(1)) xcd_barrier(bar);
     }
@@ -613,88 +626,6 @@
     }
 #undef IN
 #undef BOTH
-}
-
-namespace naive {
-__global__ void __launch_bounds__(256) k_conv(const bf16* T, const bf16* G, const float* conv_w, const float* conv_b, bf16* Y) {
-    const int i = blockIdx.x * 256 + threadIdx.x;
-    const int s = i >> 9, c = i & 511;
-    if (s >= M) return;
-    const float t1 = bf2f(T[(size_t)s * AW + c]);
-    const float t0 = (s % SEQ == 0) ? 0.f : bf2f(T[(size_t)(s - 1) * AW + c]);
-    const float t2 = (s % SEQ == SEQ - 1) ? 0.f : bf2f(T[(size_t)(s + 1) * AW + c]);
-    const float z = conv_w[c] * t0 + conv_w[512 + c] * t1 + conv_w[1024 + c] * t2 + conv_b[c];
-    Y[(size_t)s * D_MODEL + c] = (bf16)f2bf(bf2f(G[(size_t)s * AW + c]) * z);
-}
-__global__ void __launch_bounds__(64) k_attn(const bf16* Q, const bf16* K, const bf16* V, const bf16* ZG, const float* TBG, bf16* Y) {
-    __shared__ float qs[64];
-    __shared__ float ps[3 * 129];
-    __shared__ int toks[3 * 129];
-    const int lane = threadIdx.x, h = blockIdx.x & 7, tok = blockIdx.x >> 3, b = tok / SEQ, s = tok % SEQ;
-    qs[lane] = bf2f(Q[(size_t)tok * AW + h * 64 + lane]);
-    __syncthreads();
-    for (int c = 0; c < 3; ++c) {
-        const int d = c == 0 ? 1 : (c == 1 ? 4 : 16);
-        for (int j = lane; j < 129; j += 64) {
-            const int tk = s + (j - 64) * d;
-            float lg = -1e30f; int tkv = -1;
-            if (tk >= 0 && tk < SEQ) {
-                const bf16* kr = K + ((size_t)b * SEQ + tk) * AW + h * 64;
-                float dot = 0.f;
-                for (int e = 0; e < 64; ++e) dot = fmaf(qs[e], bf2f(kr[e]), dot);
-                lg = dot + TBG[(c * 8 + h) * 192 + 32 + j];
-                tkv = b * SEQ + tk;
-            }
-            ps[c * 129 + j] = lg; toks[c * 129 + j] = tkv;
-        }
-    }
-    __syncthreads();
-    float lsum = 0.f;
-    for (int j = lane; j < 387; j += 64) { const float p = toks[j] >= 0 ? exp2f(ps[j]) : 0.f; ps[j] = p; lsum += p; }
-    lsum = wave_sum(lsum);
-    __syncthreads();
-    float o = 0.f;
-    for (int j = 0; j < 387; ++j) { const int tk = toks[j]; if (tk >= 0) o = fmaf(ps[j], bf2f(V[(size_t)tk * AW + h * 64 + lane]), o); }
-    Y[(size_t)tok * D_MODEL + 512 + h * 64 + lane] = (bf16)f2bf((o / lsum) * bf2f(ZG[(size_t)tok * AW + h * 64 + lane]));
-}
-__global__ void __launch_bounds__(256) k_gemm2(const bf16* A, const float* B, const float* X, float* C) {
-    __shared__ float As[16][132];
-    __shared__ float Bs[16][132];
-    const int t = threadIdx.x, m0 = blockIdx.y * 128, n0 = blockIdx.x * 128;
-    const int ar = t >> 1, ak = (t & 1) * 8, bk = t >> 4, bn = (t & 15) * 8, ty = t >> 4, tx = t & 15;
-    float acc[8][8];
-#pragma unroll
-    for (int i = 0; i < 8; ++i)
-#pragma unroll
-        for (int j = 0; j < 8; ++j) acc[i][j] = 0.f;
-    for (int k0 = 0; k0 < 1024; k0 += 16) {
-        const v4u a = *(const v4u*)(A + (size_t)(m0 + ar) * 1024 + k0 + ak);
-        const float av[8] = {bflo(a.x), bfhi(a.x), bflo(a.y), bfhi(a.y), bflo(a.z), bfhi(a.z), bflo(a.w), bfhi(a.w)};
-        const float4 b0 = *(const float4*)(B + (size_t)(k0 + bk) * 1024 + n0 + bn);
-        const float4 b1 = *(const float4*)(B + (size_t)(k0 + bk) * 1024 + n0 + bn + 4);
-        __syncthreads();
-#pragma unroll
-        for (int i = 0; i < 8; ++i) As[ak + i][ar] = av[i];
-        *(float4*)&Bs[bk][bn] = b0; *(float4*)&Bs[bk][bn + 4] = b1;
-        __syncthreads();
-#pragma unroll
-        for (int k = 0; k < 16; ++k) {
-            float a8[8], b8[8];
-#pragma unroll
-            for (int i = 0; i < 8; ++i) a8[i] = As[k][ty * 8 + i];
-#pragma unroll
-            for (int j = 0; j < 8; ++j) b8[j] = Bs[k][tx * 8 + j];
-#pragma unroll
-            for (int i = 0; i < 8; ++i)
-#pragma unroll
-                for (int j = 0; j < 8; ++j) acc[i][j] = fmaf(a8[i], b8[j], acc[i][j]);
-        }
-    }
-#pragma unroll
-    for (int i = 0; i < 8; ++i) { const size_t row = (size_t)(m0 + ty * 8 + i);
-#pragma unroll
-        for (int j = 0; j < 8; ++j) C[row * 1024 + n0 + tx * 8 + j] = acc[i][j] + X[row * 1024 + n0 + tx * 8 + j]; }
-}
 }
 
 extern "C" void kernel_launch(void* const* d_in, const int* in_sizes, int n_in, void* d_out, int out_size, void* d_ws, size_t ws_size, hipStream_t stream) {
@@ -706,6 +637,7 @@
         if (hipFuncSetAttribute((const void*)mega, hipFuncAttributeMaxDynamicSharedMemorySize, LDS_BYTES) != hipSuccess) { fprintf(stderr, "kernel_launch: hipFuncSetAttribute failed\n"); grid = -1; return; }
         if (hipOccupancyMaxActiveBlocksPerMultiprocessor(&per_cu, (const void*)mega, NWAVES * 64, LDS_BYTES) != hipSuccess || per_cu < 1) { fprintf(stderr, "kernel_launch: occupancy query says %d blocks per CU\n", per_cu); (void)hipGetLastError(); grid = -1; return; }
         grid = cus;
+        if (grid != 256) { fprintf(stderr, "kernel_launch: built for a 256-CU device (got %d CUs)\n", cus); grid = -1; return; }
     }
     if (grid < 0) return;
     (void)hipMemsetAsync((char*)d_ws + WS_CTL, 0, CTL_ZERO_BYTES, stream);
@@ -716,17 +648,9 @@
 #if STAGE == 4
     a.ph_lo = 0; a.ph_hi = 5;
     hipLaunchKernelGGL(mega, dim3(grid), dim3(NWAVES * 64), LDS_BYTES, stream, a);
+    if (PROBE_PHASE >= 0) { a.ph_lo = PROBE_PHASE; a.ph_hi = PROBE_PHASE + 1; hipLaunchKernelGGL(mega, dim3(grid), dim3(NWAVES * 64), LDS_BYTES, stream, a); }
 #else
-    const int nper = (STAGE == 3) ? 5 : 2;
+    const int nper = 5;
     for (int p = 0; p < nper; ++p) { a.ph_lo = p; a.ph_hi = p + 1; hipLaunchKernelGGL(mega, dim3(grid), dim3(NWAVES * 64), LDS_BYTES, stream, a); }
-#if STAGE <= 2
-    naive::k_conv<<<M * 512 / 256, 256, 0, stream>>>((const bf16*)(ws + WS_T), (const bf16*)(ws + WS_G), (const float*)d_in[3], (const float*)d_in[4], (bf16*)(ws + WS_Y));
-    naive::k_attn<<<M * 8, 64, 0, stream>>>((const bf16*)(ws + WS_Q), (const bf16*)(ws + WS_K), (const bf16*)(ws + WS_V), (const bf16*)(ws + WS_ZG), (const float*)(ws + WS_TBG), (bf16*)(ws + WS_Y));
-#if STAGE == 1
-    naive::k_gemm2<<<dim3(8, M / 128), 256, 0, stream>>>((const bf16*)(ws + WS_Y), (const float*)d_in[8], (const float*)d_in[0], (float*)d_out);
-#else
-    a.ph_lo = 4; a.ph_hi = 5; hipLaunchKernelGGL(mega, dim3(grid), dim3(NWAVES * 64), LDS_BYTES, stream, a);
 #endif
-#endif
-#endif
-}
+}
```

Result: faster. 514.2 us (-3.0%).
